# Kernel optimization log

Measured on AMD Instinct MI355X. Metric: run time of the kernel, lower is better.

Reference implementation:

```python
"""One inference step (DEPTH layers) of a hybrid causal decoder trunk, run for a prompt group and a sample group that share all weights.

Layer (macaron, pre-RMSNorm everywhere):
  x = x + 0.5 * SwiGLU_1(rmsnorm(x))
  h = rmsnorm(x); z = h @ w_in   (single combined projection; columns = [u_ssm | q | k | v | gate_a | gate_b])
  branch A: S5 diagonal complex SSM (64 groups of 16 channels, one 64-dim complex state per group, ZOH),
            y = Re(C state) + D u -> gelu -> sigmoid GLU -> w_proj_a
  branch B: dilated sliding-window attention, 3 head groups x 4 heads, (window, dilation) = (128,1),(512,4),(2048,16),
            QK-norm, ALiBi, keys gathered by stride; the 3 groups are mixed per head slot by their softmax denominators -> w_proj_b
  x = x + (sigmoid(gate_a) * A + sigmoid(gate_b) * B) @ w_out
  x = x + 0.5 * SwiGLU_2(rmsnorm(x))

Inputs:
  x_prompt (BATCH, SEQ, D_MODEL), x_sample (DEC_BATCH, DEC_SEQ, D_MODEL)
  state_ssm_re / state_ssm_im (DEPTH, DEC_BATCH, SSM_GROUPS, SSM_STATE)   S5 complex state (real / imag)
  cache_kv_w128  (DEPTH, DEC_BATCH, min(128, PAST_LEN), 2, HEADS_PER_GROUP, HEAD_DIM)   last rows of (k, v), group 0
  cache_kv_w512  (DEPTH, DEC_BATCH, min(512, PAST_LEN), 2, HEADS_PER_GROUP, HEAD_DIM)   group 1
  cache_kv_w2048 (DEPTH, DEC_BATCH, min(2048, PAST_LEN), 2, HEADS_PER_GROUP, HEAD_DIM)  group 2
  then the per-layer weights (leading DEPTH axis).

Returns the tuple
  (y_prompt (BATCH, SEQ, D_MODEL), y_sample (DEC_BATCH, DEC_SEQ, D_MODEL),
   prompt_ssm_re, prompt_ssm_im (DEPTH, BATCH, SSM_GROUPS, SSM_STATE),
   prompt_kv_w128/512/2048 (DEPTH, BATCH, min(W, SEQ), 2, HEADS_PER_GROUP, HEAD_DIM),
   sample_ssm_re, sample_ssm_im (DEPTH, DEC_BATCH, SSM_GROUPS, SSM_STATE),
   sample_kv_w128/512/2048 (DEPTH, DEC_BATCH, min(W, PAST_LEN), 2, HEADS_PER_GROUP, HEAD_DIM))
Keys are stored after QK-norm. Window buffers hold the most recent rows, oldest first.
"""
import math
import jax, jax.numpy as jnp
from jax import lax

D_MODEL = 1024
BATCH = 4
SEQ = 4096
DEPTH = 1
DEC_BATCH = 32
DEC_SEQ = 1
PAST_LEN = 16384

SSM_WIDTH = D_MODEL
SSM_GROUP = 16
SSM_GROUPS = SSM_WIDTH // SSM_GROUP
SSM_STATE = 64
SSM_CHUNK = 128
DT_MIN = 0.001
DT_MAX = 0.1
HEAD_DIM = 64
HEADS_PER_GROUP = 4
DIL_WINDOWS = (128, 512, 2048)
DIL_RATES = (1, 4, 16)
N_DIL_GROUPS = 3
ATTN_HEADS = N_DIL_GROUPS * HEADS_PER_GROUP
ATTN_WIDTH = ATTN_HEADS * HEAD_DIM
SLOT_WIDTH = HEADS_PER_GROUP * HEAD_DIM
Q_BLOCK = 128
ALIBI_MAX_EXP = 8.0
D_FF = 2816
RMS_EPS = 1e-6
IN_WIDTH = SSM_WIDTH + 3 * ATTN_WIDTH + 2 * D_MODEL


F32 = jnp.float32


def _rmsnorm(x, w):
    x32 = x.astype(F32)
    y = x32 * lax.rsqrt(jnp.mean(x32 * x32, axis=-1, keepdims=True) + RMS_EPS)
    return (y * w.astype(F32)).astype(x.dtype)


def _swiglu(h, w_gate, w_up, w_down):
    return (jax.nn.silu(h @ w_gate) * (h @ w_up)) @ w_down


def _cmul(ar, ai, br, bi):
    return ar * br - ai * bi, ar * bi + ai * br


def _scan_op(e1, e2):
    a1r, a1i, b1r, b1i = e1
    a2r, a2i, b2r, b2i = e2
    ar, ai = _cmul(a2r, a2i, a1r, a1i)
    br, bi = _cmul(a2r, a2i, b1r, b1i)
    return ar, ai, br + b2r, bi + b2i


def _s5_discretise(lambda_re, lambda_im, b_re, b_im, log_dt):
    lr = jnp.minimum(lambda_re.astype(F32), -1e-4)
    li = lambda_im.astype(F32)
    dt = jnp.exp(log_dt.astype(F32))[:, None]
    mag = jnp.exp(lr * dt)
    abar_re = mag * jnp.cos(li * dt)
    abar_im = mag * jnp.sin(li * dt)
    nr = abar_re - 1.0
    ni = abar_im
    den = lr * lr + li * li
    fr = (nr * lr + ni * li) / den
    fi = (ni * lr - nr * li) / den
    bbar_re, bbar_im = _cmul(fr[..., None], fi[..., None], b_re.astype(F32), b_im.astype(F32))
    return abar_re, abar_im, bbar_re, bbar_im


def _s5_scan(u, h0_re, h0_im, abar_re, abar_im, bbar_re, bbar_im, c_re, c_im):
    bt, length = u.shape[:2]
    chunk = SSM_CHUNK if length % SSM_CHUNK == 0 else length
    n_chunks = length // chunk
    uc = u.reshape(bt, n_chunks, chunk, SSM_GROUPS, SSM_GROUP).swapaxes(0, 1)
    a_shape = (bt, chunk, SSM_GROUPS, SSM_STATE)
    ar = jnp.broadcast_to(abar_re, a_shape)
    ai = jnp.broadcast_to(abar_im, a_shape)
    c_re32 = c_re.astype(F32)
    c_im32 = c_im.astype(F32)

    def step(carry, u_blk):
        hr, hi = carry
        br = jnp.einsum('btgc,gpc->btgp', u_blk, bbar_re)
        bi = jnp.einsum('btgc,gpc->btgp', u_blk, bbar_im)
        pr, pi, sr, si = lax.associative_scan(_scan_op, (ar, ai, br, bi), axis=1)
        xr = pr * hr[:, None] - pi * hi[:, None] + sr
        xi = pr * hi[:, None] + pi * hr[:, None] + si
        y = jnp.einsum('btgp,gkp->btgk', xr, c_re32) - jnp.einsum('btgp,gkp->btgk', xi, c_im32)
        return (xr[:, -1], xi[:, -1]), y

    (hr, hi), ys = lax.scan(step, (h0_re, h0_im), uc)
    return ys.swapaxes(0, 1).reshape(bt, length, SSM_WIDTH), hr, hi


def _dilated_attention(q, kv, q_pos, window, dilation, slopes):
    dist = jnp.arange(window // dilation + 1, dtype=jnp.int32) * dilation
    penalty = slopes[:, None] * dist.astype(F32)[None, :]

    def attend(q_blk, pos_blk):
        idx = pos_blk[:, None] - dist[None, :]
        valid = idx >= 0
        kv_g = jnp.take(kv, jnp.maximum(idx, 0), axis=1)
        s = jnp.einsum('bqhd,bqkhd->bhqk', q_blk, kv_g[:, :, :, 0], preferred_element_type=F32)
        s = s - penalty[None, :, None, :]
        s = jnp.where(valid[None, None], s, -jnp.inf)
        m = jnp.max(s, axis=-1, keepdims=True)
        p = jnp.exp(s - m)
        den = jnp.sum(p, axis=-1, keepdims=True)
        o = jnp.einsum('bhqk,bqkhd->bqhd', (p / den).astype(kv.dtype), kv_g[:, :, :, 1])
        lse = (m + jnp.log(den))[..., 0].transpose(0, 2, 1)
        return o, lse

    bt, lq = q.shape[:2]
    if lq % Q_BLOCK == 0 and lq > Q_BLOCK:
        nb = lq // Q_BLOCK
        qb = q.reshape(bt, nb, Q_BLOCK, HEADS_PER_GROUP, HEAD_DIM).swapaxes(0, 1)
        pb = q_pos.reshape(nb, Q_BLOCK)
        o, lse = lax.map(lambda a: attend(a[0], a[1]), (qb, pb))
        o = o.swapaxes(0, 1).reshape(bt, lq, HEADS_PER_GROUP, HEAD_DIM)
        lse = lse.swapaxes(0, 1).reshape(bt, lq, HEADS_PER_GROUP)
        return o, lse
    return attend(q, q_pos)


def _layer(x, h0_re, h0_im, kv_past, keep_rows, p, slopes):
    bt, length = x.shape[:2]
    x = x + 0.5 * _swiglu(_rmsnorm(x, p['ffn1_norm']), p['ffn1_w_gate'], p['ffn1_w_up'], p['ffn1_w_down'])
    h = _rmsnorm(x, p['mix_norm'])
    z = h @ p['w_in']
    cuts = [SSM_WIDTH, SSM_WIDTH + ATTN_WIDTH, SSM_WIDTH + 2 * ATTN_WIDTH,
            SSM_WIDTH + 3 * ATTN_WIDTH, SSM_WIDTH + 3 * ATTN_WIDTH + D_MODEL]
    u_a, q, k, v, g_a, g_b = jnp.split(z, cuts, axis=-1)

    abar_re, abar_im, bbar_re, bbar_im = _s5_discretise(
        p['ssm_lambda_re'], p['ssm_lambda_im'], p['ssm_b_re'], p['ssm_b_im'], p['ssm_log_dt'])
    u32 = u_a.astype(F32)
    y_ssm, hr, hi = _s5_scan(u32, h0_re.astype(F32), h0_im.astype(F32),
                             abar_re, abar_im, bbar_re, bbar_im, p['ssm_c_re'], p['ssm_c_im'])
    y_ssm = jax.nn.gelu(y_ssm + p['ssm_d'].astype(F32) * u32).astype(x.dtype)
    y_a = y_ssm * jax.nn.sigmoid(y_ssm @ p['w_glu'])

    hs = (bt, length, N_DIL_GROUPS, HEADS_PER_GROUP, HEAD_DIM)
    q = _rmsnorm(q.reshape(hs), p['q_gain']) * (HEAD_DIM ** -0.5)
    k = _rmsnorm(k.reshape(hs), p['k_gain'])
    kv_new = jnp.stack([k, v.reshape(hs)], axis=3)
    outs, lses, new_kv = [], [], []
    for g in range(N_DIL_GROUPS):
        kv_g = kv_new[:, :, g]
        if kv_past is None:
            kv_all = kv_g
            offset = 0
        else:
            kv_all = jnp.concatenate([kv_past[g].astype(kv_g.dtype), kv_g], axis=1)
            offset = kv_past[g].shape[1]
        pos = offset + jnp.arange(length, dtype=jnp.int32)
        o, lse = _dilated_attention(q[:, :, g], kv_all, pos, DIL_WINDOWS[g], DIL_RATES[g], slopes[g])
        outs.append(o)
        lses.append(lse)
        new_kv.append(kv_all[:, kv_all.shape[1] - keep_rows[g]:])
    mix_w = jax.nn.softmax(jnp.stack(lses, axis=0), axis=0)
    o_b = jnp.sum(mix_w[..., None] * jnp.stack(outs, axis=0).astype(F32), axis=0)
    o_b = o_b.astype(x.dtype).reshape(bt, length, SLOT_WIDTH)

    merged = jax.nn.sigmoid(g_a) * (y_a @ p['w_proj_a']) + jax.nn.sigmoid(g_b) * (o_b @ p['w_proj_b'])
    x = x + merged @ p['w_out']
    x = x + 0.5 * _swiglu(_rmsnorm(x, p['ffn2_norm']), p['ffn2_w_gate'], p['ffn2_w_up'], p['ffn2_w_down'])
    return x, hr.astype(h0_re.dtype), hi.astype(h0_im.dtype), new_kv


def setup_inputs(seed: int = 0) -> dict:
    key = jax.random.key(seed)
    ks = iter(jax.random.split(key, 40))
    nrm = lambda shape, s: jax.random.normal(next(ks), shape, F32) * s
    L = DEPTH
    inp = {}
    inp['x_prompt'] = nrm((BATCH, SEQ, D_MODEL), 1.0)
    inp['x_sample'] = nrm((DEC_BATCH, DEC_SEQ, D_MODEL), 1.0)
    inp['state_ssm_re'] = nrm((L, DEC_BATCH, SSM_GROUPS, SSM_STATE), 0.5)
    inp['state_ssm_im'] = nrm((L, DEC_BATCH, SSM_GROUPS, SSM_STATE), 0.5)
    for w in DIL_WINDOWS:
        inp['cache_kv_w%d' % w] = nrm((L, DEC_BATCH, min(w, PAST_LEN), 2, HEADS_PER_GROUP, HEAD_DIM), 1.0)
    inp['ffn1_norm'] = 1.0 + nrm((L, D_MODEL), 0.02)
    inp['ffn1_w_gate'] = nrm((L, D_MODEL, D_FF), D_MODEL ** -0.5)
    inp['ffn1_w_up'] = nrm((L, D_MODEL, D_FF), D_MODEL ** -0.5)
    inp['ffn1_w_down'] = nrm((L, D_FF, D_MODEL), D_FF ** -0.5)
    inp['mix_norm'] = 1.0 + nrm((L, D_MODEL), 0.02)
    inp['w_in'] = nrm((L, D_MODEL, IN_WIDTH), D_MODEL ** -0.5)
    inp['ssm_lambda_re'] = -0.5 + nrm((L, SSM_GROUPS, SSM_STATE), 0.01)
    inp['ssm_lambda_im'] = jnp.pi * jnp.arange(SSM_STATE, dtype=F32) + nrm((L, SSM_GROUPS, SSM_STATE), 0.01)
    inp['ssm_b_re'] = nrm((L, SSM_GROUPS, SSM_STATE, SSM_GROUP), (2 * SSM_GROUP) ** -0.5)
    inp['ssm_b_im'] = nrm((L, SSM_GROUPS, SSM_STATE, SSM_GROUP), (2 * SSM_GROUP) ** -0.5)
    inp['ssm_c_re'] = nrm((L, SSM_GROUPS, SSM_GROUP, SSM_STATE), SSM_STATE ** -0.5)
    inp['ssm_c_im'] = nrm((L, SSM_GROUPS, SSM_GROUP, SSM_STATE), SSM_STATE ** -0.5)
    inp['ssm_d'] = nrm((L, SSM_WIDTH), 1.0)
    inp['ssm_log_dt'] = jax.random.uniform(next(ks), (L, SSM_GROUPS), F32,
                                           minval=math.log(DT_MIN), maxval=math.log(DT_MAX))
    inp['w_glu'] = nrm((L, SSM_WIDTH, SSM_WIDTH), SSM_WIDTH ** -0.5)
    inp['q_gain'] = 1.0 + nrm((L, HEAD_DIM), 0.02)
    inp['k_gain'] = 1.0 + nrm((L, HEAD_DIM), 0.02)
    inp['w_proj_a'] = nrm((L, SSM_WIDTH, D_MODEL), SSM_WIDTH ** -0.5)
    inp['w_proj_b'] = nrm((L, SLOT_WIDTH, D_MODEL), SLOT_WIDTH ** -0.5)
    inp['w_out'] = nrm((L, D_MODEL, D_MODEL), D_MODEL ** -0.5)
    inp['ffn2_norm'] = 1.0 + nrm((L, D_MODEL), 0.02)
    inp['ffn2_w_gate'] = nrm((L, D_MODEL, D_FF), D_MODEL ** -0.5)
    inp['ffn2_w_up'] = nrm((L, D_MODEL, D_FF), D_MODEL ** -0.5)
    inp['ffn2_w_down'] = nrm((L, D_FF, D_MODEL), D_FF ** -0.5)
    return inp


def reference(x_prompt, x_sample, state_ssm_re, state_ssm_im, cache_kv_w128, cache_kv_w512, cache_kv_w2048,
              ffn1_norm, ffn1_w_gate, ffn1_w_up, ffn1_w_down, mix_norm, w_in,
              ssm_lambda_re, ssm_lambda_im, ssm_b_re, ssm_b_im, ssm_c_re, ssm_c_im, ssm_d, ssm_log_dt,
              w_glu, q_gain, k_gain, w_proj_a, w_proj_b, w_out,
              ffn2_norm, ffn2_w_gate, ffn2_w_up, ffn2_w_down):
    slopes = jnp.exp2(-ALIBI_MAX_EXP * jnp.arange(1, ATTN_HEADS + 1, dtype=F32) / ATTN_HEADS)
    slopes = slopes.reshape(N_DIL_GROUPS, HEADS_PER_GROUP)
    yp, ys = x_prompt, x_sample
    p_re, p_im, s_re, s_im = [], [], [], []
    p_kv = [[], [], []]
    s_kv = [[], [], []]
    for l in range(DEPTH):
        p = dict(ffn1_norm=ffn1_norm[l], ffn1_w_gate=ffn1_w_gate[l], ffn1_w_up=ffn1_w_up[l],
                 ffn1_w_down=ffn1_w_down[l], mix_norm=mix_norm[l], w_in=w_in[l],
                 ssm_lambda_re=ssm_lambda_re[l], ssm_lambda_im=ssm_lambda_im[l],
                 ssm_b_re=ssm_b_re[l], ssm_b_im=ssm_b_im[l], ssm_c_re=ssm_c_re[l], ssm_c_im=ssm_c_im[l],
                 ssm_d=ssm_d[l], ssm_log_dt=ssm_log_dt[l], w_glu=w_glu[l], q_gain=q_gain[l], k_gain=k_gain[l],
                 w_proj_a=w_proj_a[l], w_proj_b=w_proj_b[l], w_out=w_out[l],
                 ffn2_norm=ffn2_norm[l], ffn2_w_gate=ffn2_w_gate[l], ffn2_w_up=ffn2_w_up[l],
                 ffn2_w_down=ffn2_w_down[l])
        h0 = jnp.zeros((yp.shape[0], SSM_GROUPS, SSM_STATE), yp.dtype)
        keep_p = tuple(min(w, yp.shape[1]) for w in DIL_WINDOWS)
        yp, hr, hi, kvp = _layer(yp, h0, h0, None, keep_p, p, slopes)
        past = (cache_kv_w128[l], cache_kv_w512[l], cache_kv_w2048[l])
        keep_s = tuple(c.shape[1] for c in past)
        ys, sr, si, kvs = _layer(ys, state_ssm_re[l], state_ssm_im[l], past, keep_s, p, slopes)
        p_re.append(hr)
        p_im.append(hi)
        s_re.append(sr)
        s_im.append(si)
        for g in range(N_DIL_GROUPS):
            p_kv[g].append(kvp[g])
            s_kv[g].append(kvs[g])
    return (yp, ys,
            jnp.stack(p_re), jnp.stack(p_im),
            jnp.stack(p_kv[0]), jnp.stack(p_kv[1]), jnp.stack(p_kv[2]),
            jnp.stack(s_re), jnp.stack(s_im),
            jnp.stack(s_kv[0]), jnp.stack(s_kv[1]), jnp.stack(s_kv[2]))
```

## Files before the change

kernel.hip:

```cpp
#include <hip/hip_runtime.h>
#include <cstdio>
#include <cstdint>

#define LAS __attribute__((address_space(3)))
#define GAS __attribute__((address_space(1)))
typedef unsigned short bf16;
typedef short bf16x8 __attribute__((ext_vector_type(8)));
typedef short s16x4 __attribute__((ext_vector_type(4)));
typedef float f32x2 __attribute__((ext_vector_type(2)));
typedef float f32x4 __attribute__((ext_vector_type(4)));
typedef float f32x16 __attribute__((ext_vector_type(16)));
typedef unsigned u32x2 __attribute__((ext_vector_type(2)));
typedef unsigned u32x4 __attribute__((ext_vector_type(4)));

constexpr int DM = 1024, NBATCH = 4, SEQ = 4096, MPR = NBATCH * SEQ, NSMP = 32, MP = MPR + 256, FF = 2816, NIN = 5376;
constexpr int NG = 64, GC = 16, NPS = 64, CH = 32, NCH = SEQ / CH;
constexpr int HD = 64, AW = 768, SW = 256;
constexpr float RMS_EPS = 1e-6f;
constexpr int NWAVES = 8;

constexpr size_t O_YP = 0, O_YS = O_YP + (size_t)MPR * DM, O_PSR = O_YS + (size_t)NSMP * DM, O_PSI = O_PSR + 4 * 64 * 64,
                 O_PKV0 = O_PSI + 4 * 64 * 64, O_PKV1 = O_PKV0 + (size_t)4 * 128 * 512, O_PKV2 = O_PKV1 + (size_t)4 * 512 * 512,
                 O_SSR = O_PKV2 + (size_t)4 * 2048 * 512, O_SSI = O_SSR + 32 * 64 * 64, O_SKV0 = O_SSI + 32 * 64 * 64,
                 O_SKV1 = O_SKV0 + (size_t)32 * 128 * 512, O_SKV2 = O_SKV1 + (size_t)32 * 512 * 512, O_END = O_SKV2 + (size_t)32 * 2048 * 512;

constexpr size_t MiB = 1u << 20;
constexpr size_t WS_CTL = 0, CTL_ZERO_BYTES = 1 * MiB;
constexpr size_t WS_WGU1 = 1 * MiB;
constexpr size_t WS_WD1  = 12 * MiB;
constexpr size_t WS_WIN  = 18 * MiB;
constexpr size_t WS_WGLU = 29 * MiB, WS_WPA = 31 * MiB, WS_WOUT = 33 * MiB;
constexpr size_t WS_WPB  = 35 * MiB;
constexpr size_t WS_WGU2 = 36 * MiB, WS_WD2 = 47 * MiB;
constexpr size_t WS_KT   = 53 * MiB;
constexpr size_t KT_STRIDE = 47 * 512;
constexpr size_t WS_BH   = 55 * MiB;
constexpr size_t WS_W1T  = 63 * MiB;
constexpr size_t WS_SSMP = 72 * MiB;
constexpr size_t SSMP_A32 = 0, SSMP_A1 = 64 * 64 * 2 * 4, SSMP_BB = 2 * 64 * 64 * 2 * 4;
constexpr size_t WS_XBF  = 73 * MiB;
constexpr size_t WS_SS0  = 106 * MiB;
constexpr size_t WS_SSP  = 107 * MiB;
constexpr size_t WS_HID  = 109 * MiB;
constexpr size_t WS_OG   = WS_HID;
constexpr size_t WS_LSE  = WS_HID + 48 * MiB;
constexpr size_t WS_YA   = WS_HID + 49 * MiB;
constexpr size_t WS_XR   = 199 * MiB;
constexpr size_t WS_U    = 264 * MiB;
constexpr size_t WS_HS   = 296 * MiB;
constexpr size_t WS_SST  = 304 * MiB;
constexpr size_t WS_Q    = 320 * MiB, WS_K = 345 * MiB, WS_V = 370 * MiB;
constexpr size_t WS_TB   = WS_Q;
constexpr size_t WS_GA   = 395 * MiB, WS_GB = 428 * MiB;
constexpr size_t WS_YSM  = 461 * MiB;
constexpr size_t WS_OB   = 494 * MiB;
constexpr size_t WS_US   = 503 * MiB;
constexpr size_t WS_END  = 504 * MiB;
constexpr size_t WS_SSPS = WS_US + 384 * 1024;
static_assert(WS_U + (size_t)NG * 512 * 512 * 2 <= WS_HS && WS_HS + (size_t)NG * 512 * 128 * 2 <= WS_SST && WS_SST + (size_t)NG * 512 * 128 * 4 <= WS_Q, "ws map 0");
static_assert(WS_BH + (size_t)NG * 512 * 128 * 2 <= WS_W1T && WS_OG + (size_t)3 * MPR * SW * 4 <= WS_LSE && WS_LSE + (size_t)3 * MPR * 16 <= WS_YA && WS_US + (size_t)NSMP * DM * 4 <= WS_END, "ws map 00");
static_assert(WS_HID + (size_t)MP * FF * 2 <= WS_XR && WS_YA + (size_t)MP * DM * 2 <= WS_XR && WS_XR + (size_t)MP * DM * 4 <= WS_U, "ws map");
static_assert(WS_Q + (size_t)MP * AW * 2 <= WS_K && WS_V + (size_t)MP * AW * 2 <= WS_GA && WS_TB + (size_t)MP * DM * 2 <= WS_V, "ws map 2");
static_assert(WS_GA + (size_t)MP * DM * 2 <= WS_GB && WS_GB + (size_t)MP * DM * 2 <= WS_YSM && WS_YSM + (size_t)MP * DM * 2 <= WS_OB && WS_OB + (size_t)MP * SW * 2 <= WS_US, "ws map 3");
static_assert(WS_XBF + (size_t)MP * DM * 2 <= WS_SS0 && WS_SS0 + (size_t)MP * 4 <= WS_SSP && WS_SSP + (size_t)MP * 64 <= WS_HID, "ws map 4");
static_assert(WS_KT + 64 * KT_STRIDE <= WS_BH && WS_W1T + 64 * 128 * 1024 + 256 * 1024 <= WS_SSMP, "ws map 5");

constexpr int CW_BAR = 4096;

constexpr int RING_BYTES = 131072;
constexpr int LDSCTL_OFF = RING_BYTES, MISC_OFF = LDSCTL_OFF + 320;
constexpr int LDS_BYTES = 147456;

typedef GAS unsigned gu32;
#define LDS_WAIT() asm volatile("s_waitcnt lgkmcnt(0)" ::: "memory")
#define VM_WAIT() asm volatile("s_waitcnt vmcnt(0)" ::: "memory")
__device__ __forceinline__ unsigned f2bf(float f) { unsigned u = __builtin_bit_cast(unsigned, f); return (u + 0x7fffu + ((u >> 16) & 1u)) >> 16; }
__device__ __forceinline__ unsigned pk2(float lo, float hi) { return f2bf(lo) | (f2bf(hi) << 16); }
__device__ __forceinline__ float bf2f(unsigned short b) { return __builtin_bit_cast(float, (unsigned)b << 16); }
__device__ __forceinline__ float bflo(unsigned w) { return __builtin_bit_cast(float, w << 16); }
__device__ __forceinline__ float bfhi(unsigned w) { return __builtin_bit_cast(float, w & 0xffff0000u); }
typedef __bf16 bf16x2_t __attribute__((ext_vector_type(2)));
__device__ __forceinline__ unsigned cvt_pk_bf16(float lo, float hi) { const f32x2 v = {lo, hi}; const bf16x2_t b = __builtin_convertvector(v, bf16x2_t); return __builtin_bit_cast(unsigned, b); }
__device__ __forceinline__ float fast_rcp(float x) { return __builtin_amdgcn_rcpf(x); }
__device__ __forceinline__ float fast_exp2(float x) { return __builtin_amdgcn_exp2f(x); }
__device__ __forceinline__ float sigmoidf_(float x) { return fast_rcp(1.0f + fast_exp2(-1.4426950408889634f * x)); }
__device__ __forceinline__ float gelu_tanh(float x) {
    const float u = 0.7978845608028654f * (x + 0.044715f * x * x * x);
    return x * sigmoidf_(2.0f * u);
}

#define XB_TMO      128
#define XB_XCNT(j)  (256  + 64 * (j))
#define XB_XSUB(j)  (1280 + 64 * (j))
#define XB_XGEN(j)  (2304 + 64 * (j))
#define XB_TOP      3328
#define XB_TOPGEN   3392
#define XCD_BAR_WORDS 3456
#define XB_SPIN_CAP (1u << 18)
__device__ __forceinline__ unsigned xb_ld(unsigned* p)              { return __hip_atomic_load(p, __ATOMIC_RELAXED, __HIP_MEMORY_SCOPE_AGENT); }
__device__ __forceinline__ unsigned xb_add(unsigned* p, unsigned v) { return __hip_atomic_fetch_add(p, v, __ATOMIC_RELAXED, __HIP_MEMORY_SCOPE_AGENT); }
__device__ __forceinline__ unsigned xb_xcc_id() { return (unsigned)__builtin_amdgcn_s_getreg((3 << 11) | 20) & 0xFu; }
#define XB_SPIN(cond, bar) do { unsigned _sp = 0; while (cond) { __builtin_amdgcn_s_sleep(1); \
    if ((++_sp & 255u) == 0u) { if (xb_ld(&(bar)[XB_TMO])) break; if (_sp > XB_SPIN_CAP) { atomicAdd(&(bar)[XB_TMO], 1u); break; } } } } while (0)
struct XcdBarrier { unsigned* bar; unsigned x; volatile LAS unsigned* st; };
__device__ __forceinline__ XcdBarrier xcd_barrier_post(unsigned* bar, volatile LAS unsigned* st) {
    XcdBarrier b; b.bar = bar; b.x = xb_xcc_id(); b.st = st;
    if (threadIdx.x == 0) (void)xb_add(&bar[XB_XCNT(b.x)], 1u);
    return b;
}
__device__ __forceinline__ void xcd_barrier_complete(unsigned* bar, unsigned x, unsigned& nloc, unsigned& nx) {
    const unsigned G = gridDim.x * gridDim.y * gridDim.z;
    unsigned sum, cnt, mine, sp = 0u;
    for (;;) {
        sum = 0u; cnt = 0u; mine = 0u;
#pragma unroll
        for (unsigned j = 0; j < 16; ++j) { const unsigned c = xb_ld(&bar[XB_XCNT(j)]); sum += c; cnt += (c > 0u) ? 1u : 0u; mine = (j == x) ? c : mine; }
        if (sum == G) break;
        __builtin_amdgcn_s_sleep(1);
        if ((++sp & 255u) == 0u) { if (xb_ld(&bar[XB_TMO])) break; if (sp > XB_SPIN_CAP) { atomicAdd(&bar[XB_TMO], 1u); break; } }
    }
    nloc = mine > 0u ? mine : 1u; nx = cnt > 0u ? cnt : 1u;
}
__device__ __forceinline__ void xcd_barrier(const XcdBarrier& b) {
    asm volatile("s_waitcnt vmcnt(0)" ::: "memory");
    __syncthreads();
    if (threadIdx.x == 0) {
        unsigned* bar = b.bar;
        __builtin_amdgcn_s_waitcnt(0);
        unsigned nloc = b.st[0], nx = b.st[1];
        if (nloc == 0u) { xcd_barrier_complete(bar, b.x, nloc, nx); b.st[0] = nloc; b.st[1] = nx; }
        const unsigned old = xb_add(&bar[XB_XSUB(b.x)], 1u);
        const unsigned gen = old / nloc;
        if (old + 1u == (gen + 1u) * nloc) {
            __builtin_amdgcn_fence(__ATOMIC_RELEASE, "agent");
            asm volatile("s_waitcnt vmcnt(0)" ::: "memory");
            const unsigned og = xb_add(&bar[XB_TOP], 1u);
            const unsigned tg = og / nx;
            if (og + 1u == (tg + 1u) * nx) xb_add(&bar[XB_TOPGEN], 1u);
            else XB_SPIN(xb_ld(&bar[XB_TOPGEN]) == tg, bar);
            __builtin_amdgcn_fence(__ATOMIC_ACQUIRE, "agent");
            xb_add(&bar[XB_XGEN(b.x)], 1u);
            asm volatile("s_waitcnt vmcnt(0)" ::: "memory");
        } else {
            XB_SPIN(xb_ld(&bar[XB_XGEN(b.x)]) == gen, bar);
            __builtin_amdgcn_fence(__ATOMIC_ACQUIRE, "agent");
            asm volatile("s_waitcnt vmcnt(0)" ::: "memory");
        }
    }
    __syncthreads();
}

namespace ge {
constexpr int BM = 256, BK = 64, HALF = 128, HTB = HALF * BK * 2;
__host__ __device__ __forceinline__ int lds_byte(int r, int c) { const int st = (r >> 4) * 2 + (c >> 5), rr = r & 15, cc = c & 31, ob = rr * 64 + cc * 2; return st * 1024 + (ob ^ (((ob >> 9) & 1) << 5)); }
__host__ __device__ __forceinline__ void stage_rc(int b, int& R, int& C) { const int st = b / 1024, sb = b % 1024, swz = sb ^ (((sb >> 9) & 1) << 5); R = (st >> 1) * 16 + swz / 64; C = (st & 1) * 32 + (swz % 64) / 2; }
__host__ __device__ __forceinline__ int perm32(int rho) { const int n = rho >> 4, i = rho & 15; return 8 * (i >> 2) + 4 * n + (i & 3); }

struct Seg { const char* A; const char* B; int nt, flags, geo, pm, pn, aux, bjmask; };
struct GeoDesc { int lda, ldb, toep, bdup; };

template <class Epi, class Sched, int NGEO, bool DRAIN = false>
__device__ __forceinline__ void gemm_phase(LAS unsigned char* lds, const Sched& S, const Epi& E, const GeoDesc (&gd)[NGEO]) {
    const int tid = threadIdx.x, wid = __builtin_amdgcn_readfirstlane(tid >> 6), lane = tid & 63, wr = wid >> 2, wc = wid & 3, fr = lane & 15, fq = lane >> 4;
    unsigned vA[NGEO][2], vB[NGEO][2]; int kstB[NGEO], hsA[NGEO], hsB[NGEO];
#pragma unroll
    for (int g = 0; g < NGEO; ++g) {
#pragma unroll
        for (int i = 0; i < 2; ++i) { int R, C; stage_rc(tid * 16 + i * 8192, R, C); const int Rb = (R & ~31) + perm32(R & 31);
            vA[g][i] = (unsigned)(R * gd[g].lda + C * 2);
            vB[g][i] = gd[g].toep ? (unsigned)((((Rb >> 4) - (C >> 4) + 15) * 256 + (Rb & 15) * 16 + (C & 15)) * 2) : (unsigned)(Rb * gd[g].ldb + C * 2); }
        kstB[g] = gd[g].toep ? -2048 : 128; hsA[g] = HALF * gd[g].lda; hsB[g] = gd[g].toep ? 4096 : (gd[g].bdup ? 0 : HALF * gd[g].ldb);
    }
    const unsigned ldsw = (unsigned)wid * 1024u;
    const int aoff = lds_byte(wr * 64 + fr, fq * 8), boff = lds_byte(wc * 32 + fr, fq * 8);
#define GE_SA(b, h) (((b) * 2 + (h)) * HTB)
#define GE_SB(b, h) ((4 + (b) * 2 + (h)) * HTB)
#define GE_VA(g, i) (NGEO == 1 ? vA[0][i] : ((g) ? vA[NGEO - 1][i] : vA[0][i]))
#define GE_VB(g, i) (NGEO == 1 ? vB[0][i] : ((g) ? vB[NGEO - 1][i] : vB[0][i]))
#define GE_KSB(g) (NGEO == 1 ? kstB[0] : ((g) ? kstB[NGEO - 1] : kstB[0]))
#define GE_HSA(g) (NGEO == 1 ? hsA[0] : ((g) ? hsA[NGEO - 1] : hsA[0]))
#define GE_HSB(g) (NGEO == 1 ? hsB[0] : ((g) ? hsB[NGEO - 1] : hsB[0]))
#define GE_STAGE(bufoff, gbase, v0, v1) do { \
        __builtin_amdgcn_global_load_lds((const unsigned*)((const char*)(gbase) + (v0)), (LAS unsigned*)(lds + (bufoff) + ldsw), 16, 0, 0); \
        __builtin_amdgcn_global_load_lds((const unsigned*)((const char*)(gbase) + (v1)), (LAS unsigned*)(lds + (bufoff) + ldsw + 8192), 16, 0, 0); } while (0)
#define GE_STAGE_A(bufoff, gbase, g) GE_STAGE(bufoff, gbase, GE_VA(g, 0), GE_VA(g, 1))
#define GE_STAGE_B(bufoff, gbase, g) GE_STAGE(bufoff, gbase, GE_VB(g, 0), GE_VB(g, 1))
#define GE_LDA(dst, b, h) do { _Pragma("unroll") for (int m = 0; m < 4; ++m) _Pragma("unroll") for (int k = 0; k < 2; ++k) dst[m][k] = *(const LAS bf16x8*)(lds + GE_SA(b, h) + aoff + m * 2048 + k * 1024); } while (0)
#define GE_LDB(dst, b, h) do { _Pragma("unroll") for (int n = 0; n < 2; ++n) _Pragma("unroll") for (int k = 0; k < 2; ++k) dst[n][k] = *(const LAS bf16x8*)(lds + GE_SB(b, h) + boff + n * 2048 + k * 1024); } while (0)
#define GE_MMA(ai, bj, At, Bt) do { __builtin_amdgcn_s_setprio(1); _Pragma("unroll") for (int m = 0; m < 4; ++m) _Pragma("unroll") for (int n = 0; n < 2; ++n) _Pragma("unroll") for (int k = 0; k < 2; ++k) \
        acc[ai][bj][m][n] = __builtin_amdgcn_mfma_f32_16x16x32_bf16(Bt[n][k], At[m][k], acc[ai][bj][m][n], 0, 0, 0); __builtin_amdgcn_s_setprio(0); } while (0)
#define GE_WAIT_V(n) asm volatile("s_waitcnt vmcnt(" #n ")" ::: "memory")
#define GE_WAIT_L(n) asm volatile("s_waitcnt lgkmcnt(" #n ")" ::: "memory")
#define GE_BAR __builtin_amdgcn_s_barrier()
#define GE_SCHED __builtin_amdgcn_sched_barrier(0)
    Seg cur, nxt; int si = 0;
    if (!S.seg(0, cur)) return;
    f32x4 acc[2][2][4][2];
#pragma unroll
    for (int a = 0; a < 2; ++a)
#pragma unroll
        for (int b = 0; b < 2; ++b)
#pragma unroll
            for (int m = 0; m < 4; ++m)
#pragma unroll
                for (int n = 0; n < 2; ++n) acc[a][b][m][n] = (f32x4){0.f, 0.f, 0.f, 0.f};
    bf16x8 At[4][2], B0[2][2], B1[2][2];
    const char* cA = cur.A; const char* cB = cur.B; int cg = cur.geo;
    {
        GE_STAGE_B(GE_SB(0, 0), cB, cg); GE_STAGE_B(GE_SB(0, 1), cB + GE_HSB(cg), cg); GE_STAGE_A(GE_SA(0, 0), cA, cg); GE_STAGE_A(GE_SA(0, 1), cA + GE_HSA(cg), cg);
        if (wr == 1) GE_BAR;
        GE_WAIT_V(2); GE_BAR;
        GE_STAGE_B(GE_SB(1, 0), cB + GE_KSB(cg), cg); GE_STAGE_A(GE_SA(1, 0), cA + 128, cg); GE_STAGE_B(GE_SB(1, 1), cB + GE_HSB(cg) + GE_KSB(cg), cg);
        GE_WAIT_V(6); GE_BAR;
    }
    for (;;) {
        const bool has_next = S.seg(si + 1, nxt);
        const char* nA = has_next ? nxt.A : cA; const char* nB = has_next ? nxt.B : cB; const int ng = has_next ? nxt.geo : cg;
        const int nt = cur.nt;
        for (int t = 0; t < nt; t += 2) {
            const bool last = (t == nt - 2);
            const int g2 = last ? ng : cg;
            const char* a1 = cA + (size_t)(t + 1) * 128;
            const char* a2 = last ? nA : cA + (size_t)(t + 2) * 128;
            const char* b2 = last ? nB : cB + (long)(t + 2) * GE_KSB(cg);
            const char* a3 = a2 + 128; const char* b3 = b2 + GE_KSB(g2);
            GE_LDB(B0, 0, 0); GE_LDB(B1, 0, 1); GE_SCHED; GE_LDA(At, 0, 0); GE_STAGE_A(GE_SA(1, 1), a1 + GE_HSA(cg), cg);
            GE_WAIT_V(8); GE_WAIT_L(0); GE_BAR; GE_MMA(0, 0, At, B0); GE_MMA(0, 1, At, B1); GE_BAR; GE_SCHED;
            GE_LDA(At, 0, 1); GE_STAGE_B(GE_SB(0, 0), b2, g2); GE_STAGE_B(GE_SB(0, 1), b2 + GE_HSB(g2), g2); GE_STAGE_A(GE_SA(0, 0), a2, g2);
            GE_WAIT_V(8); GE_WAIT_L(0); GE_BAR; GE_MMA(1, 0, At, B0); GE_MMA(1, 1, At, B1); GE_BAR; GE_SCHED;
            GE_LDB(B0, 1, 0); GE_LDB(B1, 1, 1); GE_SCHED; GE_LDA(At, 1, 0); GE_STAGE_A(GE_SA(0, 1), a2 + GE_HSA(g2), g2);
            GE_WAIT_V(8); GE_WAIT_L(0); GE_BAR; GE_MMA(0, 0, At, B0); GE_MMA(0, 1, At, B1); GE_BAR; GE_SCHED;
            GE_LDA(At, 1, 1); GE_STAGE_B(GE_SB(1, 0), b3, g2); GE_STAGE_B(GE_SB(1, 1), b3 + GE_HSB(g2), g2); GE_STAGE_A(GE_SA(1, 0), a3, g2);
            GE_WAIT_V(8); GE_WAIT_L(0); GE_BAR; GE_MMA(1, 0, At, B0); GE_MMA(1, 1, At, B1); GE_BAR; GE_SCHED;
        }
        const bool epi = (cur.flags & 1) != 0;
        if (epi) {
            if (wr == 0) GE_BAR;
            if (!(DRAIN && !has_next)) E.template run<2, 4>(acc, cur, wr, wc, fr, fq);
        }
        if (!has_next) break;
        if (epi) {
#pragma unroll
            for (int a = 0; a < 2; ++a)
#pragma unroll
                for (int b = 0; b < 2; ++b)
#pragma unroll
                    for (int m = 0; m < 4; ++m)
#pragma unroll
                        for (int n = 0; n < 2; ++n) acc[a][b][m][n] = (f32x4){0.f, 0.f, 0.f, 0.f};
        }
        cur = nxt; cA = nA; cB = nB; cg = ng; ++si;
        if (epi) { if (wr == 1) GE_BAR; }
    }
    GE_WAIT_V(0);
    GE_BAR;
    if constexpr (DRAIN) E.drain(acc, cur, wr, wc, fr, fq, lds);
#undef GE_SA
#undef GE_SB
#undef GE_VA
#undef GE_VB
#undef GE_KSB
#undef GE_HSA
#undef GE_HSB
#undef GE_STAGE
#undef GE_STAGE_A
#undef GE_STAGE_B
#undef GE_LDA
#undef GE_LDB
#undef GE_MMA
#undef GE_WAIT_V
#undef GE_WAIT_L
#undef GE_BAR
#undef GE_SCHED
}

struct StdSched {
    const char* A; const char* B; size_t atile, btile; int nM, nN, nt, nwg, G, c;
    __device__ void init(const void* A_, int lda, const void* B_, int ldb, int M, int N, int K, int G_, int c_) {
        A = (const char*)A_; B = (const char*)B_; atile = (size_t)BM * lda; btile = (size_t)BM * ldb; nM = M / BM; nN = N / BM; nt = K / BK; nwg = nM * nN; G = G_; c = c_; }
    __device__ __forceinline__ bool seg(int i, Seg& s) const {
        const long L = (long)i * G + c; if (L >= nwg) return false;
        int wgid = (int)L; { const int q = nwg / 8, r = nwg % 8, xcd = wgid % 8, off = wgid / 8; wgid = (xcd < r ? xcd * (q + 1) : r * (q + 1) + (xcd - r) * q) + off; }
        const int nig = 4 * nN, gid = wgid / nig, fm = gid * 4, gsz = (nM - fm) < 4 ? (nM - fm) : 4;
        const int pm = fm + ((wgid % nig) % gsz), pn = (wgid % nig) / gsz;
        s.A = A + (size_t)pm * atile; s.B = B + (size_t)pn * btile; s.nt = nt; s.flags = 1; s.geo = 0; s.pm = pm; s.pn = pn; s.aux = i; s.bjmask = 3; return true;
    }
};
}

struct Args { const float* in[31]; float* out; unsigned char* ws; int ph_lo, ph_hi; };
struct Frame {
    LAS unsigned char* lds;
    int tid, lane, wave, G, bid;
    const Args* a;
    float* out;
    unsigned char* ws;
};
#define FIN(k) (F.a->in[k])
__device__ __forceinline__ float wave_sum(float v) {
#pragma unroll
    for (int o = 1; o < 64; o <<= 1) v += __shfl_xor(v, o);
    return v;
}
__device__ __forceinline__ float wave_max(float v) {
#pragma unroll
    for (int o = 1; o < 64; o <<= 1) v = fmaxf(v, __shfl_xor(v, o));
    return v;
}

constexpr int KVR0 = 32 * 127, KVR1 = KVR0 + 32 * 511, KVNR = KVR1 + 32 * 2047;
constexpr int BGW_P0 = 9, BGW_T = 24, BGW_XS = 4, BGW_XA = 5;
constexpr int BGW_S2 = 6, BGW_S7 = 4, BGW_S8 = 5, BGW_S9 = 4, BGW_S11 = 6, BG_NF = 224;
constexpr int BGO_P0 = 0, BGO_P1 = BGO_P0 + 256 * BGW_P0, BGO_P3 = BGO_P1 + 128 * BGW_T, BGO_XS = BGO_P3 + 192 * BGW_T, BGO_XA = BGO_XS + 128 * BGW_XS,
              BGO_P10 = BGO_XA + 128 * BGW_XA, BGO_S2 = BGO_P10 + 128 * BGW_T, BGO_S7 = BGO_S2 + BG_NF * BGW_S2, BGO_S8 = BGO_S7 + BG_NF * BGW_S7,
              BGO_S9 = BGO_S8 + BG_NF * BGW_S8, BGO_S11 = BGO_S9 + BG_NF * BGW_S9, BGW_TOT = BGO_S11 + BG_NF * BGW_S11;
__device__ __forceinline__ void kv_row_ptrs(Frame& F, int rho, const GAS f32x4*& src, GAS f32x4*& dst) {
    const int g = rho < KVR0 ? 0 : (rho < KVR1 ? 1 : 2);
    const int e = rho - (g == 0 ? 0 : (g == 1 ? KVR0 : KVR1)), Wm1 = (128 << (2 * g)) - 1, sb = e / Wm1, rr = e - sb * Wm1;
    const size_t ro = ((size_t)sb * (Wm1 + 1) + rr) * 128;
    src = (const GAS f32x4*)FIN(4 + g) + ro + 128; dst = (GAS f32x4*)(F.out + (g == 0 ? O_SKV0 : g == 1 ? O_SKV1 : O_SKV2)) + ro;
}
__device__ __forceinline__ void bg_copy(Frame& F, int wlo, int whi, int rank, int nw) {
    const int r_lo = (int)((long)KVNR * wlo / BGW_TOT), r_hi = (int)((long)KVNR * whi / BGW_TOT);
    for (int r0 = r_lo + 8 * rank; r0 < r_hi; r0 += 8 * nw) {
        f32x4 t[16]; GAS f32x4* dp[8];
#pragma unroll
        for (int k = 0; k < 8; ++k) { const int rho = (r0 + k < r_hi) ? r0 + k : r_lo; const GAS f32x4* sp; kv_row_ptrs(F, rho, sp, dp[k]); if (r0 + k >= r_hi) dp[k] = nullptr;
            t[2 * k] = __builtin_nontemporal_load(sp + F.lane); t[2 * k + 1] = __builtin_nontemporal_load(sp + 64 + F.lane); }
#pragma unroll
        for (int k = 0; k < 8; ++k) if (dp[k]) { __builtin_nontemporal_store(t[2 * k], dp[k] + F.lane); __builtin_nontemporal_store(t[2 * k + 1], dp[k] + 64 + F.lane); }
    }
}


__device__ __forceinline__ void p0_transpose_item(const float* W, int K, int N, bf16* WT, int drow0, LAS float* scr, int k0, int n0, const float* scale, int lane) {
    float wv[32];
#pragma unroll
    for (int i = 0; i < 32; ++i) { const int kk = 2 * i + (lane >> 5); wv[i] = __builtin_nontemporal_load(W + (size_t)(k0 + kk) * N + n0 + (lane & 31)); }
    if (scale) {
#pragma unroll
        for (int i = 0; i < 32; ++i) wv[i] *= scale[k0 + 2 * i + (lane >> 5)];
    }
#pragma unroll
    for (int i = 0; i < 32; ++i) scr[(2 * i + (lane >> 5)) * 33 + (lane & 31)] = wv[i];
    LDS_WAIT(); asm volatile("" ::: "memory");
    const int c = lane & 7;
#pragma unroll
    for (int j = 0; j < 4; ++j) { const int n = (lane >> 3) + 8 * j; const LAS float* s = scr + (8 * c) * 33 + n;
        u32x4 o; o.x = pk2(s[0 * 33], s[1 * 33]); o.y = pk2(s[2 * 33], s[3 * 33]); o.z = pk2(s[4 * 33], s[5 * 33]); o.w = pk2(s[6 * 33], s[7 * 33]);
        *(GAS u32x4*)(WT + (size_t)(drow0 + n) * K + k0 + 8 * c) = o; }
    LDS_WAIT(); asm volatile("" ::: "memory");
}
__device__ __forceinline__ int rmap_ident(int n0) { return n0; }
__device__ __forceinline__ int rmap_gate(int n0) { return 256 * (n0 >> 7) + (n0 & 127); }
__device__ __forceinline__ int rmap_up(int n0) { return 256 * (n0 >> 7) + 128 + (n0 & 127); }
__device__ __forceinline__ int rmap_win(int n0) { const int cl = n0 & 255; return (n0 & ~255) + 128 * ((cl & 63) >> 5) + 32 * (cl >> 6); }

__device__ __forceinline__ void sincos_rev(float r, float& s, float& c) {
    const float q = rintf(4.0f * r); const float f = r - 0.25f * q;
    const float x = f * 6.283185307179586f, z = x * x;
    const float sp = x + x * z * (-1.6666654611e-1f + z * (8.3321608736e-3f + z * (-1.9515295891e-4f)));
    const float cp = 1.0f - 0.5f * z + z * z * (4.166664568298827e-2f + z * (-1.388731625493765e-3f + z * 2.443315711809948e-5f));
    const int qi = ((int)q) & 3;
    s = (qi == 0) ? sp : (qi == 1) ? cp : (qi == 2) ? -sp : -cp;
    c = (qi == 0) ? cp : (qi == 1) ? -sp : (qi == 2) ? -cp : sp;
}
struct SsmP { float a, rb, fr, fi; };
__device__ __forceinline__ SsmP ssm_param(const Frame& F, int g, int p) {
    const float lr = fminf(FIN(13)[g * 64 + p], -1e-4f), li = FIN(14)[g * 64 + p];
    const float dt = __expf(FIN(20)[g]);
    SsmP o; o.a = lr * dt; const float b = li * dt; o.rb = b * 0.15915494309189535f;
    float s, c; sincos_rev(o.rb, s, c);
    const float a = o.a;
    const float em1 = (fabsf(a) < 0.1f) ? a * (1.0f + a * (0.5f + a * (0.16666667f + a * (0.041666668f + a * (0.0083333338f + a * 0.0013888889f))))) : (__expf(a) - 1.0f);
    float sh, chh; sincos_rev(0.5f * o.rb, sh, chh);
    const float cm1 = -2.0f * sh * sh;
    const float nr = em1 * c + cm1, ni = (em1 + 1.0f) * s;
    const float den = lr * lr + li * li;
    o.fr = (nr * lr + ni * li) / den; o.fi = (ni * lr - nr * li) / den;
    return o;
}
__device__ __forceinline__ void ssm_pow(const SsmP& P, int k, float& re, float& im) {
    const float mag = __expf(P.a * (float)k); float s, c; sincos_rev(P.rb * (float)k, s, c); re = mag * c; im = mag * s;
}
__device__ __forceinline__ void p0_ssm_task(const Frame& F, int g, int j, LAS float* scr) {
    const int lane = F.lane, p = lane;
    const SsmP P = ssm_param(F, g, p);
    const float* bre = FIN(15) + (size_t)(g * 64 + p) * 16; const float* bim = FIN(16) + (size_t)(g * 64 + p) * 16;
    float bbr[16], bbi[16];
#pragma unroll
    for (int c = 0; c < 16; ++c) { const float br = bre[c], bi = bim[c]; bbr[c] = P.fr * br - P.fi * bi; bbi[c] = P.fr * bi + P.fi * br; }
    bf16* KT = (bf16*)(F.ws + WS_KT) + (size_t)g * (KT_STRIDE / 2);
    bf16* BH = (bf16*)(F.ws + WS_BH) + (size_t)g * 512 * 128;
    bf16* W1T = (bf16*)(F.ws + WS_W1T) + (size_t)g * 128 * 512;
    { float ar, ai; ssm_pow(P, j, ar, ai);
#pragma unroll
      for (int c = 0; c < 16; ++c) { scr[p * 16 + c] = ar * bbr[c] - ai * bbi[c]; scr[1024 + p * 16 + c] = ar * bbi[c] + ai * bbr[c]; }
      LDS_WAIT(); asm volatile("" ::: "memory");
      const int co = lane >> 2, ci = 4 * (lane & 3);
      const float* cre = FIN(17) + (size_t)(g * 16 + co) * 64; const float* cim = FIN(18) + (size_t)(g * 16 + co) * 64;
      f32x4 acc = (f32x4){0.f, 0.f, 0.f, 0.f};
      for (int pp = 0; pp < 64; ++pp) { const float cr = cre[pp], cii = cim[pp];
          const f32x4 er = *(const LAS f32x4*)(scr + pp * 16 + ci), ei = *(const LAS f32x4*)(scr + 1024 + pp * 16 + ci);
          acc += cr * er - cii * ei; }
      if (j == 0) { const float dv = FIN(19)[g * 16 + co];
#pragma unroll
          for (int k = 0; k < 4; ++k) if (ci + k == co) acc[k] += dv; }
      u32x2 o; o.x = pk2(acc[0], acc[1]); o.y = pk2(acc[2], acc[3]);
      *(GAS u32x2*)(KT + (size_t)(j + 15) * 256 + co * 16 + ci) = o;
      LDS_WAIT(); asm volatile("" ::: "memory");
    }
    { float ar, ai; ssm_pow(P, j + 1, ar, ai);
#pragma unroll 4
      for (int co = 0; co < 16; ++co) { const float cr = FIN(17)[(size_t)(g * 16 + co) * 64 + p], cii = FIN(18)[(size_t)(g * 16 + co) * 64 + p];
          bf16* row = BH + (size_t)(j * 16 + co) * 128;
          row[p] = (bf16)f2bf(cr * ar - cii * ai); row[64 + p] = (bf16)f2bf(-(cr * ai + cii * ar)); }
    }
    { float ar, ai; ssm_pow(P, 31 - j, ar, ai);
      u32x4 r0, r1, i0, i1; float er[16], ei[16];
#pragma unroll
      for (int c = 0; c < 16; ++c) { er[c] = ar * bbr[c] - ai * bbi[c]; ei[c] = ar * bbi[c] + ai * bbr[c]; }
      r0.x = pk2(er[0], er[1]); r0.y = pk2(er[2], er[3]); r0.z = pk2(er[4], er[5]); r0.w = pk2(er[6], er[7]);
      r1.x = pk2(er[8], er[9]); r1.y = pk2(er[10], er[11]); r1.z = pk2(er[12], er[13]); r1.w = pk2(er[14], er[15]);
      i0.x = pk2(ei[0], ei[1]); i0.y = pk2(ei[2], ei[3]); i0.z = pk2(ei[4], ei[5]); i0.w = pk2(ei[6], ei[7]);
      i1.x = pk2(ei[8], ei[9]); i1.y = pk2(ei[10], ei[11]); i1.z = pk2(ei[12], ei[13]); i1.w = pk2(ei[14], ei[15]);
      GAS u32x4* wr_ = (GAS u32x4*)(W1T + (size_t)p * 512 + j * 16); wr_[0] = r0; wr_[1] = r1;
      GAS u32x4* wi_ = (GAS u32x4*)(W1T + (size_t)(64 + p) * 512 + j * 16); wi_[0] = i0; wi_[1] = i1;
    }
    if (j == 0) {
        for (int q = lane; q < 480; q += 64) ((GAS u32x4*)KT)[q] = (u32x4){0u, 0u, 0u, 0u};
        float* sp = (float*)(F.ws + WS_SSMP);
        float ar, ai; ssm_pow(P, 32, ar, ai);
        sp[SSMP_A32 / 4 + (g * 64 + p) * 2] = ar; sp[SSMP_A32 / 4 + (g * 64 + p) * 2 + 1] = ai;
        ssm_pow(P, 1, ar, ai);
        sp[SSMP_A1 / 4 + (g * 64 + p) * 2] = ar; sp[SSMP_A1 / 4 + (g * 64 + p) * 2 + 1] = ai;
#pragma unroll
        for (int c = 0; c < 16; ++c) { sp[SSMP_BB / 4 + ((size_t)(g * 64 + p) * 16 + c) * 2] = bbr[c]; sp[SSMP_BB / 4 + ((size_t)(g * 64 + p) * 16 + c) * 2 + 1] = bbi[c]; }
    }
}
__device__ __forceinline__ void p0_prologue(Frame& F) {
    LAS float* scr = (LAS float*)(F.lds + F.wave * 16384);
    const int gw = F.bid * NWAVES + F.wave, NGW = F.G * NWAVES;
    constexpr int I_G = (DM / 64) * (FF / 32), I_D = (FF / 64) * (DM / 32), I_IN = (DM / 64) * (NIN / 32), I_SQ = (DM / 64) * (DM / 32), I_PB = (SW / 64) * (DM / 32);
    constexpr int NITEMS = 4 * I_G + 2 * I_D + I_IN + 3 * I_SQ + I_PB;
    for (int it = gw; it < NITEMS; it += NGW) {
        int r = it;
#define TR_ITEM(cnt, W_, K_, N_, WT_, rmap, scale_) if (r < (cnt)) { const int nblk = (N_) / 32, kb = r / nblk, nb = r % nblk; \
            p0_transpose_item(W_, K_, N_, (bf16*)(F.ws + (WT_)), rmap(32 * nb), scr, 64 * kb, 32 * nb, scale_, F.lane); continue; } r -= (cnt);
        TR_ITEM(I_G, FIN(8), DM, FF, WS_WGU1, rmap_gate, FIN(7))
        TR_ITEM(I_G, FIN(9), DM, FF, WS_WGU1, rmap_up, FIN(7))
        TR_ITEM(I_D, FIN(10), FF, DM, WS_WD1, rmap_ident, nullptr)
        TR_ITEM(I_IN, FIN(12), DM, NIN, WS_WIN, rmap_win, FIN(11))
        TR_ITEM(I_SQ, FIN(21), DM, DM, WS_WGLU, rmap_ident, nullptr)
        TR_ITEM(I_SQ, FIN(24), DM, DM, WS_WPA, rmap_ident, nullptr)
        TR_ITEM(I_SQ, FIN(26), DM, DM, WS_WOUT, rmap_ident, nullptr)
        TR_ITEM(I_PB, FIN(25), SW, DM, WS_WPB, rmap_ident, nullptr)
        TR_ITEM(I_G, FIN(28), DM, FF, WS_WGU2, rmap_gate, FIN(27))
        TR_ITEM(I_G, FIN(29), DM, FF, WS_WGU2, rmap_up, FIN(27))
        TR_ITEM(I_D, FIN(30), FF, DM, WS_WD2, rmap_ident, nullptr)
#undef TR_ITEM
    }
    {
        bf16* XB = (bf16*)(F.ws + WS_XBF); float* SS0 = (float*)(F.ws + WS_SS0);
        for (int m0 = 2 * gw; m0 < MPR + NSMP; m0 += 2 * NGW) {
            f32x4 v[2][4];
#pragma unroll
            for (int r = 0; r < 2; ++r) { const int m = m0 + r; const float* xrow = (m < MPR) ? FIN(0) + (size_t)m * DM : FIN(1) + (size_t)(m - MPR) * DM;
                const GAS f32x4* xr = (const GAS f32x4*)xrow + F.lane;
#pragma unroll
                for (int j = 0; j < 4; ++j) v[r][j] = __builtin_nontemporal_load(xr + 64 * j); }
#pragma unroll
            for (int r = 0; r < 2; ++r) { const int m = m0 + r; float s = 0.f;
#pragma unroll
                for (int j = 0; j < 4; ++j) s += (v[r][j].x * v[r][j].x + v[r][j].y * v[r][j].y) + (v[r][j].z * v[r][j].z + v[r][j].w * v[r][j].w);
                s = wave_sum(s);
                GAS u32x2* o8 = (GAS u32x2*)(XB + (size_t)m * DM) + F.lane;
#pragma unroll
                for (int j = 0; j < 4; ++j) { u32x2 o; o.x = pk2(v[r][j].x, v[r][j].y); o.y = pk2(v[r][j].z, v[r][j].w); o8[64 * j] = o; }
                if (F.lane == 0) SS0[m] = s; }
        }
    }
    for (int t = gw; t < NG * 32; t += NGW) p0_ssm_task(F, t >> 5, t & 31, scr);
    if (F.G == 256) bg_copy(F, BGO_P0 + F.bid * BGW_P0, BGO_P0 + (F.bid + 1) * BGW_P0, F.wave, NWAVES);
    else bg_copy(F, (int)((long)BGW_TOT * F.bid / F.G), (int)((long)BGW_TOT * (F.bid + 1) / F.G), F.wave, NWAVES);
}


typedef f32x4 AccT[2][2][4][2];
__device__ __forceinline__ float rsq(float x) { return __builtin_amdgcn_rsqf(x); }
__device__ __forceinline__ float row_rstd16(const float* ssp, int row) {
    const GAS f32x4* p = (const GAS f32x4*)(ssp + (size_t)row * 16);
    const f32x4 a = p[0], b = p[1], c = p[2], d = p[3];
    const float s = ((a.x + a.y) + (a.z + a.w)) + ((b.x + b.y) + (b.z + b.w)) + ((c.x + c.y) + (c.z + c.w)) + ((d.x + d.y) + (d.z + d.w));
    return rsq(s * (1.0f / DM) + RMS_EPS);
}
__device__ __forceinline__ u32x4 pack8(const f32x4& a, const f32x4& b) { u32x4 w; w.x = cvt_pk_bf16(a[0], a[1]); w.y = cvt_pk_bf16(a[2], a[3]); w.z = cvt_pk_bf16(b[0], b[1]); w.w = cvt_pk_bf16(b[2], b[3]); return w; }
__device__ __forceinline__ void unpack8(const u32x4 w, f32x4& a, f32x4& b) { a = (f32x4){bflo(w.x), bfhi(w.x), bflo(w.y), bfhi(w.y)}; b = (f32x4){bflo(w.z), bfhi(w.z), bflo(w.w), bfhi(w.w)}; }

constexpr int RSTAB_OFF = 131584, RSTAB_S_OFF = RSTAB_OFF + 8 * 1024;
static_assert(RSTAB_S_OFF + 128 <= LDS_BYTES && RSTAB_OFF >= MISC_OFF + 128, "LDS map");
template <class Sched> __device__ __forceinline__ void fill_rstd(Frame& F, const Sched& S, const float* ss, int npart) {
    LAS float* tab = (LAS float*)(F.lds + RSTAB_OFF); LAS float* tabs = (LAS float*)(F.lds + RSTAB_S_OFF);
    ge::Seg sg;
    for (int i = 0; i < 8 && S.seg(i, sg); ++i) if (F.tid < 256) { const int row = sg.pm * 256 + F.tid;
        tab[i * 256 + F.tid] = (npart == 1) ? rsq(ss[row] * (1.0f / DM) + RMS_EPS) : row_rstd16(ss, row); }
    if (F.tid < NSMP) { const int row = MPR + F.tid; float r;
        if (npart == 1) r = rsq(ss[row] * (1.0f / DM) + RMS_EPS);
        else { const GAS f32x4* pp = (const GAS f32x4*)((const float*)(F.ws + WS_SSPS) + F.tid * 32); float sm = 0.f;
#pragma unroll
            for (int k = 0; k < 8; ++k) { const f32x4 v = pp[k]; sm += (v.x + v.y) + (v.z + v.w); }
            r = rsq(sm * (1.0f / DM) + RMS_EPS); }
        tabs[F.tid] = r; }
    __syncthreads();
}
struct EpiGateUp {
    const LAS float* rs; bf16* HID;
    template <int AI_N = 2, int M_N = 4> __device__ __forceinline__ void run(const AccT& acc, const ge::Seg& u, int wr, int wc, int fr, int fq) const {
        const int row0 = u.pm * 256 + wr * 64 + fr, col0 = u.pn * 128 + wc * 32 + 8 * fq; const LAS float* rp = rs + u.aux * 256 + wr * 64 + fr;
        float rv[AI_N][M_N];
#pragma unroll
        for (int ai = 0; ai < AI_N; ++ai)
#pragma unroll
            for (int m = 0; m < M_N; ++m) rv[ai][m] = rp[ai * 128 + m * 16];
#pragma unroll
        for (int ai = 0; ai < AI_N; ++ai)
#pragma unroll
            for (int m = 0; m < M_N; ++m) { const int row = row0 + ai * 128 + m * 16; const float rstd = rv[ai][m];
                f32x4 h[2];
#pragma unroll
                for (int n = 0; n < 2; ++n)
#pragma unroll
                    for (int i = 0; i < 4; ++i) { const float g = acc[ai][0][m][n][i] * rstd, up = acc[ai][1][m][n][i] * rstd; h[n][i] = g * sigmoidf_(g) * up; }
                *(GAS u32x4*)(HID + (size_t)row * FF + col0) = pack8(h[0], h[1]); }
    }
};
template <bool FINAL> struct EpiResid {
    float alpha; bf16* xb; float* ssp; float* out; float* ssps;
    template <int AI_N = 2, int M_N = 4> __device__ __forceinline__ void run(const AccT& acc, const ge::Seg& u, int wr, int wc, int fr, int fq) const {
        const int row0 = u.pm * 256 + wr * 64 + fr, col0 = u.pn * 256 + wc * 32 + 8 * fq;
#pragma unroll
        for (int ai = 0; ai < AI_N; ++ai) {
            u32x4 bw[M_N][2];
#pragma unroll
            for (int m = 0; m < M_N; ++m)
#pragma unroll
                for (int bj = 0; bj < 2; ++bj) bw[m][bj] = *(const GAS u32x4*)(xb + (size_t)(row0 + ai * 128 + m * 16) * DM + col0 + bj * 128);
#pragma unroll
            for (int m = 0; m < M_N; ++m) { const int row = row0 + ai * 128 + m * 16; float sq = 0.f;
                const size_t doff = (row < MPR) ? O_YP + (size_t)row * DM : O_YS + (size_t)(row - MPR) * DM;
#pragma unroll
                for (int bj = 0; bj < 2; ++bj) if ((u.bjmask >> bj) & 1) { const size_t off = (size_t)row * DM + col0 + bj * 128;
                    f32x4 b0, b1; unpack8(bw[m][bj], b0, b1);
                    const f32x4 o0 = b0 + alpha * acc[ai][bj][m][0], o1 = b1 + alpha * acc[ai][bj][m][1];
                    if (FINAL) { *(GAS f32x4*)(out + doff + col0 + bj * 128) = o0; *(GAS f32x4*)(out + doff + col0 + bj * 128 + 4) = o1; }
                    else { *(GAS u32x4*)(xb + off) = pack8(o0, o1);
                        sq += (o0[0] * o0[0] + o0[1] * o0[1]) + (o0[2] * o0[2] + o0[3] * o0[3]) + (o1[0] * o1[0] + o1[1] * o1[1]) + (o1[2] * o1[2] + o1[3] * o1[3]); } }
                if (!FINAL) { sq += __shfl_xor(sq, 16); sq += __shfl_xor(sq, 32);
                    if (fq == 0) { if (u.bjmask == 3) ssp[(size_t)row * 16 + u.pn * 4 + wc] = sq; else ssps[(size_t)(row - MPR) * 32 + u.pn * 8 + wc * 2 + (u.bjmask >> 1)] = sq; } } }
        }
    }
};
struct EpiWin {
    const LAS float* rs; bf16 *U, *Q, *K, *V, *GA, *GB; float* US; const float *qg, *kg; float* out;
    __device__ __forceinline__ float* kvdst(int grp, int row, int which) const {
        const int W = 128 << (2 * grp);
        if (row < MPR) { const int b = row >> 12, t = row & 4095; if (t < SEQ - W) return nullptr;
            return out + (grp == 0 ? O_PKV0 : grp == 1 ? O_PKV1 : O_PKV2) + ((size_t)(b * W + t - (SEQ - W)) * 2 + which) * 256; }
        const int sb = row - MPR; return out + (grp == 0 ? O_SKV0 : grp == 1 ? O_SKV1 : O_SKV2) + ((size_t)(sb * W + W - 1) * 2 + which) * 256;
    }
    template <int AI_N = 2, int M_N = 4> __device__ __forceinline__ void run(const AccT& acc, const ge::Seg& u, int wr, int wc, int fr, int fq) const {
        const int row0 = u.pm * 256 + wr * 64 + fr, pn = u.pn, cl0 = 64 * wc + 8 * fq; const LAS float* rp = rs + u.aux * 256 + wr * 64 + fr;
        float rv[AI_N][M_N];
#pragma unroll
        for (int ai = 0; ai < AI_N; ++ai)
#pragma unroll
            for (int m = 0; m < M_N; ++m) rv[ai][m] = rp[ai * 128 + m * 16];
        f32x4 gn[2][2];
        if (pn >= 4 && pn < 10) { const float* gp = (pn < 7) ? qg : kg; const float sc = (pn < 7) ? 0.125f : 1.0f;
#pragma unroll
            for (int bj = 0; bj < 2; ++bj) { gn[bj][0] = *(const GAS f32x4*)(gp + 32 * bj + 8 * fq) * sc; gn[bj][1] = *(const GAS f32x4*)(gp + 32 * bj + 8 * fq + 4) * sc; } }
#pragma unroll
        for (int ai = 0; ai < AI_N; ++ai)
#pragma unroll
            for (int m = 0; m < M_N; ++m) { const int row = row0 + ai * 128 + m * 16;
                const float rstd = rv[ai][m];
                f32x4 v[2][2];
#pragma unroll
                for (int bj = 0; bj < 2; ++bj)
#pragma unroll
                    for (int n = 0; n < 2; ++n) v[bj][n] = acc[ai][bj][m][n] * rstd;
                if (pn < 4) {
#pragma unroll
                    for (int bj = 0; bj < 2; ++bj) { const int c = 256 * pn + cl0 + 32 * bj, g = c >> 4, c0 = c & 15;
                        if (row < MPR) { const int b = row >> 12, t = row & 4095; *(GAS u32x4*)(U + ((size_t)((g * 4 + b) * SEQ + t)) * 16 + c0) = pack8(v[bj][0], v[bj][1]); }
                        else { float* d = US + (size_t)(row - MPR) * DM + c; *(GAS f32x4*)d = v[bj][0]; *(GAS f32x4*)(d + 4) = v[bj][1]; } }
                } else if (pn < 10) {
                    const bool isq = pn < 7; const int grp = isq ? pn - 4 : pn - 7;
                    float sq = 0.f;
#pragma unroll
                    for (int bj = 0; bj < 2; ++bj)
#pragma unroll
                        for (int n = 0; n < 2; ++n) sq += (v[bj][n][0] * v[bj][n][0] + v[bj][n][1] * v[bj][n][1]) + (v[bj][n][2] * v[bj][n][2] + v[bj][n][3] * v[bj][n][3]);
                    sq += __shfl_xor(sq, 16); sq += __shfl_xor(sq, 32);
                    const float r = rsq(sq * (1.0f / HD) + RMS_EPS);
                    float* kd = isq ? nullptr : kvdst(grp, row, 0);
#pragma unroll
                    for (int bj = 0; bj < 2; ++bj) { const int d0 = 32 * bj + 8 * fq;
                        const f32x4 o0 = v[bj][0] * r * gn[bj][0], o1 = v[bj][1] * r * gn[bj][1];
                        *(GAS u32x4*)((isq ? Q : K) + (size_t)row * AW + grp * 256 + wc * 64 + d0) = pack8(o0, o1);
                        if (kd) { *(GAS f32x4*)(kd + wc * 64 + d0) = o0; *(GAS f32x4*)(kd + wc * 64 + d0 + 4) = o1; } }
                } else if (pn < 13) {
                    const int grp = pn - 10; float* vd = kvdst(grp, row, 1);
#pragma unroll
                    for (int bj = 0; bj < 2; ++bj) { const int d0 = 32 * bj + 8 * fq;
                        *(GAS u32x4*)(V + (size_t)row * AW + grp * 256 + wc * 64 + d0) = pack8(v[bj][0], v[bj][1]);
                        if (vd) { *(GAS f32x4*)(vd + wc * 64 + d0) = v[bj][0]; *(GAS f32x4*)(vd + wc * 64 + d0 + 4) = v[bj][1]; } }
                } else {
                    bf16* G = pn < 17 ? GA : GB; const int cb = 256 * (pn < 17 ? pn - 13 : pn - 17);
#pragma unroll
                    for (int bj = 0; bj < 2; ++bj) { f32x4 s0, s1;
#pragma unroll
                        for (int i = 0; i < 4; ++i) { s0[i] = sigmoidf_(v[bj][0][i]); s1[i] = sigmoidf_(v[bj][1][i]); }
                        *(GAS u32x4*)(G + (size_t)row * DM + cb + cl0 + 32 * bj) = pack8(s0, s1); }
                } }
    }
};
struct EpiState {
    float* SST;
    template <int AI_N = 2, int M_N = 4> __device__ __forceinline__ void run(const AccT& acc, const ge::Seg& u, int wr, int wc, int fr, int fq) const {
        const int r0 = u.pm * 256 + wr * 64 + fr;
#pragma unroll
        for (int ai = 0; ai < AI_N; ++ai)
#pragma unroll
            for (int m = 0; m < M_N; ++m) { float* d = SST + ((size_t)u.aux * 512 + r0 + ai * 128 + m * 16) * 128 + wc * 32 + 8 * fq;
                *(GAS f32x4*)d = acc[ai][0][m][0]; *(GAS f32x4*)(d + 4) = acc[ai][0][m][1]; }
    }
};
struct EpiStateLds {
    template <int AI_N = 2, int M_N = 4> __device__ __forceinline__ void run(const AccT&, const ge::Seg&, int, int, int, int) const {}
    __device__ __forceinline__ void drain(const AccT& acc, const ge::Seg&, int wr, int wc, int fr, int fq, LAS unsigned char* lds) const {
#pragma unroll
        for (int ai = 0; ai < 2; ++ai)
#pragma unroll
            for (int m = 0; m < 4; ++m) { const int row = ai * 128 + wr * 64 + m * 16 + fr, sl = (wc * 32 + 8 * fq) ^ (8 * fr);
                LAS float* d = (LAS float*)lds + row * 128 + sl; *(LAS f32x4*)d = acc[ai][0][m][0]; *(LAS f32x4*)(d + 4) = acc[ai][0][m][1]; }
    }
};
struct EpiSsmY {
    bf16* YS;
    template <int AI_N = 2, int M_N = 4> __device__ __forceinline__ void run(const AccT& acc, const ge::Seg& u, int wr, int wc, int fr, int fq) const {
        const int g = u.aux, r0 = u.pm * 256 + wr * 64 + fr;
#pragma unroll
        for (int ai = 0; ai < AI_N; ++ai)
#pragma unroll
            for (int m = 0; m < M_N; ++m) { const int r = r0 + ai * 128 + m * 16, b = r >> 7, chunk = r & 127;
#pragma unroll
                for (int bj = 0; bj < 2; ++bj) { const int slot = 128 * bj + 32 * wc + 8 * fq, tp = 16 * u.pn + (slot >> 4), co0 = slot & 15;
                    f32x4 y0 = acc[ai][bj][m][0], y1 = acc[ai][bj][m][1];
#pragma unroll
                    for (int i = 0; i < 4; ++i) { y0[i] = gelu_tanh(y0[i]); y1[i] = gelu_tanh(y1[i]); }
                    const size_t tok = (size_t)b * SEQ + chunk * CH + tp;
                    *(GAS u32x4*)(YS + tok * DM + g * 16 + co0) = pack8(y0, y1); } }
    }
};
template <int MODE> struct EpiElem {
    const bf16* P; const bf16* Q2; bf16* O;
    template <int AI_N = 2, int M_N = 4> __device__ __forceinline__ void run(const AccT& acc, const ge::Seg& u, int wr, int wc, int fr, int fq) const {
        const int row0 = u.pm * 256 + wr * 64 + fr, col0 = u.pn * 256 + wc * 32 + 8 * fq;
#pragma unroll
        for (int ai = 0; ai < AI_N; ++ai) {
            u32x4 pw[M_N][2], qw[M_N][2];
#pragma unroll
            for (int m = 0; m < M_N; ++m)
#pragma unroll
                for (int bj = 0; bj < 2; ++bj) if ((u.bjmask >> bj) & 1) { const size_t off = (size_t)(row0 + ai * 128 + m * 16) * DM + col0 + bj * 128;
                    pw[m][bj] = *(const GAS u32x4*)(P + off); if (MODE == 2) qw[m][bj] = *(const GAS u32x4*)(Q2 + off); }
#pragma unroll
            for (int m = 0; m < M_N; ++m)
#pragma unroll
                for (int bj = 0; bj < 2; ++bj) if ((u.bjmask >> bj) & 1) { const size_t off = (size_t)(row0 + ai * 128 + m * 16) * DM + col0 + bj * 128;
                    f32x4 p0, p1; unpack8(pw[m][bj], p0, p1);
                    f32x4 o0, o1; const f32x4 a0 = acc[ai][bj][m][0], a1 = acc[ai][bj][m][1];
                    if (MODE == 0) {
#pragma unroll
                        for (int i = 0; i < 4; ++i) { o0[i] = p0[i] * sigmoidf_(a0[i]); o1[i] = p1[i] * sigmoidf_(a1[i]); }
                    } else if (MODE == 1) { o0 = p0 * a0; o1 = p1 * a1; }
                    else { f32x4 q0, q1; unpack8(qw[m][bj], q0, q1); o0 = p0 * a0 + q0; o1 = p1 * a1 + q1; }
                    *(GAS u32x4*)(O + off) = pack8(o0, o1); }
        }
    }
};

template <class Epi>
__device__ __forceinline__ void skinny_unit(LAS unsigned char* lds, const bf16* A, int lda, const bf16* Bt, int ldb, int K, const Epi& E, int pn, int wc, int bjmask) {
    const int tid = threadIdx.x, w = __builtin_amdgcn_readfirstlane(tid >> 6), lane = tid & 63, fr = lane & 15, fq = lane >> 4;
    const int kw = K / 8, k00 = w * kw;
    f32x4 acc[2][2][2];
#pragma unroll
    for (int b = 0; b < 2; ++b)
#pragma unroll
        for (int m = 0; m < 2; ++m)
#pragma unroll
            for (int n = 0; n < 2; ++n) acc[b][m][n] = (f32x4){0.f, 0.f, 0.f, 0.f};
    const bf16* Ar = A + (size_t)(MPR + fr) * lda + k00 + 8 * fq;
    const bf16* Br = Bt + (size_t)(pn * 256 + 32 * wc + 8 * (fr >> 2) + (fr & 3)) * ldb + k00 + 8 * fq;
#pragma unroll 4
    for (int ks = 0; ks < kw; ks += 32) {
        bf16x8 a[2];
#pragma unroll
        for (int m = 0; m < 2; ++m) a[m] = *(const GAS bf16x8*)(Ar + (size_t)(16 * m) * lda + ks);
#pragma unroll
        for (int b = 0; b < 2; ++b) if ((bjmask >> b) & 1) {
#pragma unroll
            for (int n = 0; n < 2; ++n) { const bf16x8 bf = *(const GAS bf16x8*)(Br + (size_t)(128 * b + 4 * n) * ldb + ks);
#pragma unroll
                for (int m = 0; m < 2; ++m) acc[b][m][n] = __builtin_amdgcn_mfma_f32_16x16x32_bf16(bf, a[m], acc[b][m][n], 0, 0, 0); } }
    }
    LAS f32x4* T = (LAS f32x4*)lds;
#define SK_WR(slot) do { _Pragma("unroll") for (int b = 0; b < 2; ++b) _Pragma("unroll") for (int m = 0; m < 2; ++m) _Pragma("unroll") for (int n = 0; n < 2; ++n) T[(slot) * 512 + (((b * 2 + m) * 2 + n) * 64) + lane] = acc[b][m][n]; } while (0)
#define SK_ADD(slot) do { _Pragma("unroll") for (int b = 0; b < 2; ++b) _Pragma("unroll") for (int m = 0; m < 2; ++m) _Pragma("unroll") for (int n = 0; n < 2; ++n) acc[b][m][n] = acc[b][m][n] + T[(slot) * 512 + (((b * 2 + m) * 2 + n) * 64) + lane]; } while (0)
    if (w >= 4) SK_WR(w - 4);
    __syncthreads();
    if (w < 4) SK_ADD(w);
    if (w == 2 || w == 3) SK_WR(4 + (w - 2));
    __syncthreads();
    if (w < 2) SK_ADD(4 + w);
    if (w == 1) SK_WR(6);
    __syncthreads();
    if (w == 0) {
        SK_ADD(6);
        AccT o;
#pragma unroll
        for (int b = 0; b < 2; ++b)
#pragma unroll
            for (int m = 0; m < 2; ++m)
#pragma unroll
                for (int n = 0; n < 2; ++n) o[0][b][m][n] = acc[b][m][n];
        ge::Seg u; u.A = nullptr; u.B = nullptr; u.nt = 0; u.flags = 1; u.geo = 0; u.pm = MPR / 256; u.pn = pn; u.aux = 0; u.bjmask = bjmask;
        E.template run<1, 2>(o, u, 0, wc, fr, fq);
    }
#undef SK_WR
#undef SK_ADD
    __syncthreads();
}
template <bool SPLIT, class Epi>
__device__ __forceinline__ void skinny_phase(Frame& F, const void* A, int lda, const void* Bt, int ldb, int N, int K, const Epi& E) {
    const int nS = SPLIT ? N / 32 : N / 64;
    for (int j = F.G - 1 - F.bid; j < nS; j += F.G) {
        if (SPLIT) skinny_unit(F.lds, (const bf16*)A, lda, (const bf16*)Bt, ldb, K, E, j >> 3, (j >> 1) & 3, 1 << (j & 1));
        else skinny_unit(F.lds, (const bf16*)A, lda, (const bf16*)Bt, ldb, K, E, j >> 2, j & 3, 3); }
}

struct StateSched {
    const char* U; const char* W1T; int G, c;
    __device__ __forceinline__ bool seg(int i, ge::Seg& s) const {
        const int un = i * G + c; if (un >= 128) return false;
        const int g = un >> 1, pm = un & 1;
        s.A = U + ((size_t)g * 512 + 256 * pm) * 1024; s.B = W1T + (size_t)g * 128 * 1024; s.nt = 8; s.flags = 1; s.geo = 0; s.pm = pm; s.pn = 0; s.aux = g; s.bjmask = 3; return true;
    }
};
struct SsmYSched {
    const char* HS; const char* BH; const char* U; const char* KT; int G, c;
    __device__ __forceinline__ bool seg(int i, ge::Seg& s) const {
        const int un = (i >> 1) * G + c; if (un >= 256) return false;
        const int g = un >> 2, pm = (un >> 1) & 1, pn = un & 1;
        s.pm = pm; s.pn = pn; s.aux = g; s.bjmask = 3;
        if ((i & 1) == 0) { s.A = HS + ((size_t)g * 512 + 256 * pm) * 256; s.B = BH + ((size_t)g * 512 + 256 * pn) * 256; s.nt = 2; s.flags = 0; s.geo = 0; }
        else { s.A = U + ((size_t)g * 512 + 256 * pm) * 1024; s.B = KT + (size_t)g * KT_STRIDE + (size_t)(16 * pn) * 512; s.nt = 4 * (pn + 1); s.flags = 1; s.geo = 1; }
        return true;
    }
};

struct SsmYSchedB {
    const char* HS; const char* BH; const char* U; const char* KT; int c;
    __device__ __forceinline__ bool seg(int i, ge::Seg& s) const {
        if (i >= 4) return false;
        const int g = c >> 1, pm = c & 1, pn = i >> 1;
        s.pm = pm; s.pn = pn; s.aux = g; s.bjmask = 3;
        if ((i & 1) == 0) { s.A = HS + ((size_t)g * 512 + 256 * pm) * 256; s.B = BH + ((size_t)g * 512 + 256 * pn) * 256; s.nt = 2; s.flags = 0; s.geo = 0; }
        else { s.A = U + ((size_t)g * 512 + 256 * pm) * 1024; s.B = KT + (size_t)g * KT_STRIDE + (size_t)(16 * pn) * 512; s.nt = 4 * (pn + 1); s.flags = 1; s.geo = 1; }
        return true;
    }
};

constexpr int ATT_RB = 144;
constexpr int ATT_K = 0, ATT_V = 384 * ATT_RB;
constexpr float LOG2E = 1.4426950408889634f, LN2 = 0.6931471805599453f;
__device__ __forceinline__ float alibi_slope(int g, int hc) { return exp2f(-8.0f * (float)(4 * g + hc + 1) / 12.0f); }
__device__ __forceinline__ void attn_item(Frame& F, int it) {
    const int g = it >> 8, rem = it & 255, b = rem >> 6, hc = (rem >> 4) & 3, idx = rem & 15;
    const int dsh = 2 * g, d = 1 << dsh, r = idx & (d - 1), qb = idx >> dsh, i0 = qb * 256;
    const bf16* Qg = (const bf16*)(F.ws + WS_Q) + g * 256 + hc * 64;
    const bf16* Kg = (const bf16*)(F.ws + WS_K) + g * 256 + hc * 64;
    const bf16* Vg = (const bf16*)(F.ws + WS_V) + g * 256 + hc * 64;
    LAS unsigned char* lds = F.lds;
    {
        const int piece = F.tid & 7;
#pragma unroll
        for (int pass = 0; pass < 6; ++pass) { const int rho = pass * 64 + (F.tid >> 3), i = i0 - 128 + rho;
            u32x4 kv = (u32x4){0u, 0u, 0u, 0u}, vv = kv;
            if (i >= 0) { const size_t tok = (size_t)b * SEQ + (size_t)i * d + r; kv = *(const GAS u32x4*)(Kg + tok * AW + piece * 8); vv = *(const GAS u32x4*)(Vg + tok * AW + piece * 8); }
            *(LAS u32x4*)(lds + ATT_K + rho * ATT_RB + piece * 16) = kv; *(LAS u32x4*)(lds + ATT_V + rho * ATT_RB + piece * 16) = vv; }
    }
    __syncthreads();
    const int w = F.wave, lane = F.lane, ql = lane & 31, h = lane >> 5;
    const size_t tokq = (size_t)b * SEQ + (size_t)(i0 + 32 * w + ql) * d + r;
    bf16x8 qf[4];
#pragma unroll
    for (int s = 0; s < 4; ++s) qf[s] = *(const GAS bf16x8*)(Qg + tokq * AW + 16 * s + 8 * h);
    f32x16 st[5];
#pragma unroll
    for (int j = 0; j < 5; ++j) { st[j] = (f32x16){0.f, 0.f, 0.f, 0.f, 0.f, 0.f, 0.f, 0.f, 0.f, 0.f, 0.f, 0.f, 0.f, 0.f, 0.f, 0.f};
#pragma unroll
        for (int s = 0; s < 4; ++s) { const bf16x8 kf = *(const LAS bf16x8*)(lds + ATT_K + (32 * w + 32 * j + ql) * ATT_RB + (16 * s + 8 * h) * 2);
            st[j] = __builtin_amdgcn_mfma_f32_32x32x16_bf16(kf, qf[s], st[j], 0, 0, 0); } }
    const float sl2 = alibi_slope(g, hc) * (float)d * LOG2E;
    float mx = -3.0e38f;
#pragma unroll
    for (int j = 0; j < 5; ++j)
#pragma unroll
        for (int rg = 0; rg < 16; ++rg) { const int kvl = (rg & 3) + 8 * (rg >> 2) + 4 * h, delta = 128 + ql - 32 * j - kvl, ikv = i0 - 128 + 32 * w + 32 * j + kvl;
            const bool ok = (delta >= 0) && (delta <= 128) && (ikv >= 0);
            const float s2 = ok ? (st[j][rg] * LOG2E - sl2 * (float)delta) : -3.0e38f;
            st[j][rg] = s2; mx = fmaxf(mx, s2); }
    mx = fmaxf(mx, __shfl_xor(mx, 32));
    float den = 0.f;
#pragma unroll
    for (int j = 0; j < 5; ++j)
#pragma unroll
        for (int rg = 0; rg < 16; ++rg) { const float p = fast_exp2(st[j][rg] - mx); st[j][rg] = p; den += p; }
    den += __shfl_xor(den, 32);
    const float inv = 1.0f / den;
    if (h == 0) ((float*)(F.ws + WS_LSE))[((size_t)g * MPR + tokq) * 4 + hc] = (mx + __log2f(den)) * LN2;
    const int qq = (lane & 15) >> 2, pp = lane & 3, gsel = (lane >> 4) & 1;
    f32x16 o[2];
#pragma unroll
    for (int db = 0; db < 2; ++db) { o[db] = (f32x16){0.f, 0.f, 0.f, 0.f, 0.f, 0.f, 0.f, 0.f, 0.f, 0.f, 0.f, 0.f, 0.f, 0.f, 0.f, 0.f}; }
#pragma unroll
    for (int j = 0; j < 5; ++j)
#pragma unroll
        for (int sp = 0; sp < 2; ++sp) {
            u32x4 pw; pw.x = cvt_pk_bf16(st[j][8 * sp + 0] * inv, st[j][8 * sp + 1] * inv); pw.y = cvt_pk_bf16(st[j][8 * sp + 2] * inv, st[j][8 * sp + 3] * inv);
            pw.z = cvt_pk_bf16(st[j][8 * sp + 4] * inv, st[j][8 * sp + 5] * inv); pw.w = cvt_pk_bf16(st[j][8 * sp + 6] * inv, st[j][8 * sp + 7] * inv);
            const bf16x8 pa = __builtin_bit_cast(bf16x8, pw);
#pragma unroll
            for (int db = 0; db < 2; ++db) {
                LAS unsigned char* vp = lds + ATT_V + (32 * w + 32 * j + 16 * sp + 4 * h + qq) * ATT_RB + (32 * db + 16 * gsel + 4 * pp) * 2;
                const s16x4 lo = __builtin_bit_cast(s16x4, __builtin_amdgcn_ds_read_tr16_b64_v4i16((LAS s16x4*)vp));
                const s16x4 hi = __builtin_bit_cast(s16x4, __builtin_amdgcn_ds_read_tr16_b64_v4i16((LAS s16x4*)(vp + 8 * ATT_RB)));
                const bf16x8 vb = (bf16x8){lo[0], lo[1], lo[2], lo[3], hi[0], hi[1], hi[2], hi[3]};
                o[db] = __builtin_amdgcn_mfma_f32_32x32x16_bf16(pa, vb, o[db], 0, 0, 0); } }
    const int odd = lane & 1;
    bf16* OG = (bf16*)(F.ws + WS_OG) + (size_t)g * MPR * SW + hc * 64 + ((lane & 31) - odd) + 32 * odd;
#pragma unroll
    for (int rg = 0; rg < 16; ++rg) { const int qrow = (rg & 3) + 8 * (rg >> 2) + 4 * h; const size_t tok = (size_t)b * SEQ + (size_t)(i0 + 32 * w + qrow) * d + r;
        const float p0 = __shfl_xor(o[0][rg], 1), p1 = __shfl_xor(o[1][rg], 1);
        *(GAS unsigned*)(OG + tok * SW) = odd ? cvt_pk_bf16(p1, o[1][rg]) : cvt_pk_bf16(o[0][rg], p0); }
    __syncthreads();
}
constexpr size_t WS_SOG = WS_US + 128 * 1024, WS_SLSE = WS_US + 256 * 1024;
__device__ __forceinline__ void attn_sample_task(Frame& F, int task, int scr) {
    const int g = task % 3, sh = task / 3, sb = sh >> 2, hc = sh & 3, lane = F.lane;
    LAS float* ps = (LAS float*)(F.lds + scr);
    const int W = 128 << (2 * g), d = 1 << (2 * g);
    const float* cache = FIN(4 + g) + (size_t)sb * W * 512;
    const float* newkv = F.out + (g == 0 ? O_SKV0 : g == 1 ? O_SKV1 : O_SKV2) + ((size_t)(sb * W + W - 1) * 2) * 256;
    const bf16* Qs = (const bf16*)(F.ws + WS_Q) + (size_t)(MPR + sb) * AW + g * 256 + hc * 64;
    const float slope = alibi_slope(g, hc);
    float s0, s1, s2;
    {   u32x4 qw[8]; f32x4 k0[16], k1[16];
        const float* kr0 = (lane == 0) ? newkv + hc * 64 : cache + (size_t)(W - lane * d) * 512 + hc * 64;
        const float* kr1 = cache + (size_t)(W - (lane + 64) * d) * 512 + hc * 64;
#pragma unroll
        for (int c = 0; c < 8; ++c) qw[c] = *(const GAS u32x4*)(Qs + 8 * c);
#pragma unroll
        for (int c = 0; c < 16; ++c) { k0[c] = *(const GAS f32x4*)(kr0 + 4 * c); k1[c] = *(const GAS f32x4*)(kr1 + 4 * c); }
        float d0 = 0.f, d1 = 0.f;
#pragma unroll
        for (int c = 0; c < 16; ++c) { const unsigned w0 = qw[c >> 1][(c & 1) * 2], w1 = qw[c >> 1][(c & 1) * 2 + 1];
            const float q0 = bflo(w0), q1 = bfhi(w0), q2 = bflo(w1), q3 = bfhi(w1);
            d0 += (k0[c][0] * q0 + k0[c][1] * q1) + (k0[c][2] * q2 + k0[c][3] * q3);
            d1 += (k1[c][0] * q0 + k1[c][1] * q1) + (k1[c][2] * q2 + k1[c][3] * q3); }
        s0 = d0 - slope * (float)(lane * d); s1 = d1 - slope * (float)((lane + 64) * d);
        const float* kr2 = cache + hc * 64;
        const int kg = lane >> 4, dc = lane & 15;
        f32x4 va[16];
#pragma unroll
        for (int c = 0; c < 16; ++c) k0[c] = *(const GAS f32x4*)(kr2 + 4 * c);
#pragma unroll
        for (int k = 0; k < 16; ++k) { const int j = 4 * k + kg; const float* vr = (j == 0) ? newkv + 256 + hc * 64 : cache + (size_t)(W - j * d) * 512 + 256 + hc * 64; va[k] = *(const GAS f32x4*)(vr + 4 * dc); }
        float d2 = 0.f;
#pragma unroll
        for (int c = 0; c < 16; ++c) { const unsigned w0 = qw[c >> 1][(c & 1) * 2], w1 = qw[c >> 1][(c & 1) * 2 + 1];
            d2 += (k0[c][0] * bflo(w0) + k0[c][1] * bfhi(w0)) + (k0[c][2] * bflo(w1) + k0[c][3] * bfhi(w1)); }
        s2 = (lane == 0) ? d2 - slope * (float)(128 * d) : -3.0e38f;
        const float m = wave_max(fmaxf(fmaxf(s0, s1), s2));
        const float p0 = __expf(s0 - m), p1 = __expf(s1 - m), p2 = __expf(s2 - m);
        const float den = wave_sum(p0 + p1 + p2);
        ps[lane] = p0; ps[64 + lane] = p1; ps[128 + lane] = p2;
        LDS_WAIT(); asm volatile("" ::: "memory");
        f32x4 vb[17];
#pragma unroll
        for (int k = 0; k < 17; ++k) { const int j = 4 * (16 + k) + kg; const int jj = j <= 128 ? j : 128; vb[k] = *(const GAS f32x4*)(cache + (size_t)(W - jj * d) * 512 + 256 + hc * 64 + 4 * dc); }
        f32x4 o = (f32x4){0.f, 0.f, 0.f, 0.f};
#pragma unroll
        for (int k = 0; k < 16; ++k) o += ps[4 * k + kg] * va[k];
#pragma unroll
        for (int k = 0; k < 17; ++k) { const int j = 4 * (16 + k) + kg; o += (j <= 128 ? ps[j] : 0.f) * vb[k]; }
#pragma unroll
        for (int c = 0; c < 4; ++c) { o[c] += __shfl_xor(o[c], 16); o[c] += __shfl_xor(o[c], 32); }
        LDS_WAIT(); asm volatile("" ::: "memory");
        if (lane < 16) *(GAS f32x4*)((float*)(F.ws + WS_SOG) + (size_t)(sh * 3 + g) * 64 + 4 * dc) = o * (1.0f / den);
        if (lane == 0) ((float*)(F.ws + WS_SLSE))[sh * 3 + g] = m + __logf(den);
    }
}
__device__ __forceinline__ void sample_mix(Frame& F) {
    const int gt = F.bid * (NWAVES * 64) + F.tid;
    if (gt < NSMP * 4 * 64) { const int sh = gt >> 6, dim = gt & 63, sb = sh >> 2, hc = sh & 3;
        const float lv = ((const float*)(F.ws + WS_SLSE))[sh * 3 + (F.lane % 3)];
        const float l0 = __shfl(lv, 0), l1 = __shfl(lv, 1), l2 = __shfl(lv, 2);
        const float mx = fmaxf(fmaxf(l0, l1), l2); const float w0 = __expf(l0 - mx), w1 = __expf(l1 - mx), w2 = __expf(l2 - mx);
        const float* og = (const float*)(F.ws + WS_SOG) + (size_t)sh * 3 * 64 + dim;
        const float ob = (w0 * og[0] + w1 * og[64] + w2 * og[128]) / (w0 + w1 + w2);
        ((bf16*)(F.ws + WS_OB))[(size_t)(MPR + sb) * SW + hc * 64 + dim] = (bf16)f2bf(ob); }
}

__device__ __forceinline__ void p5_combine(Frame& F) {
    const size_t gt = (size_t)F.bid * (NWAVES * 64) + F.tid, NT = (size_t)F.G * NWAVES * 64;
    const float* LSE = (const float*)(F.ws + WS_LSE); const GAS u32x2* OG = (const GAS u32x2*)(F.ws + WS_OG); bf16* OB = (bf16*)(F.ws + WS_OB);
    for (size_t e = gt; e < (size_t)MPR * 64; e += NT) { const size_t tok = e >> 6; const int hc = (int)(e >> 4) & 3;
        const float l0 = LSE[tok * 4 + hc], l1 = LSE[((size_t)MPR + tok) * 4 + hc], l2 = LSE[((size_t)2 * MPR + tok) * 4 + hc];
        const float mx = fmaxf(fmaxf(l0, l1), l2); const float w0 = __expf(l0 - mx), w1 = __expf(l1 - mx), w2 = __expf(l2 - mx); const float inv = 1.0f / (w0 + w1 + w2);
        const u32x2 aw = OG[e], bw = OG[(size_t)MPR * 64 + e], cw = OG[(size_t)2 * MPR * 64 + e];
        const f32x4 a = (f32x4){bflo(aw.x), bfhi(aw.x), bflo(aw.y), bfhi(aw.y)}, b = (f32x4){bflo(bw.x), bfhi(bw.x), bflo(bw.y), bfhi(bw.y)}, c = (f32x4){bflo(cw.x), bfhi(cw.x), bflo(cw.y), bfhi(cw.y)};
        const f32x4 o = (w0 * a + w1 * b + w2 * c) * inv;
        u32x2 pk; pk.x = cvt_pk_bf16(o[0], o[1]); pk.y = cvt_pk_bf16(o[2], o[3]);
        *(GAS u32x2*)(OB + e * 4) = pk; }
}
__device__ __forceinline__ void p5_carry(Frame& F, int g, int b) {
    const int p = F.lane;
    const float* sp = (const float*)(F.ws + WS_SSMP);
    const float ar = sp[SSMP_A32 / 4 + (g * 64 + p) * 2], ai = sp[SSMP_A32 / 4 + (g * 64 + p) * 2 + 1];
    const float* SST = (const float*)(F.ws + WS_SST) + ((size_t)g * 512 + b * 128) * 128; bf16* HS = (bf16*)(F.ws + WS_HS) + ((size_t)g * 512 + b * 128) * 128;
    float hr = 0.f, hi = 0.f;
    for (int cb = 0; cb < NCH; cb += 16) { float sr[16], si[16];
#pragma unroll
        for (int k = 0; k < 16; ++k) { sr[k] = SST[(size_t)(cb + k) * 128 + p]; si[k] = SST[(size_t)(cb + k) * 128 + 64 + p]; }
#pragma unroll
        for (int k = 0; k < 16; ++k) { HS[(size_t)(cb + k) * 128 + p] = (bf16)f2bf(hr); HS[(size_t)(cb + k) * 128 + 64 + p] = (bf16)f2bf(hi);
            const float nr = ar * hr - ai * hi + sr[k], ni = ar * hi + ai * hr + si[k]; hr = nr; hi = ni; } }
    F.out[O_PSR + (size_t)(b * 64 + g) * 64 + p] = hr; F.out[O_PSI + (size_t)(b * 64 + g) * 64 + p] = hi;
}
__device__ __forceinline__ void p5_carry_lds(Frame& F, int g, int b, int bl) {
    const int p = F.lane;
    const float* sp = (const float*)(F.ws + WS_SSMP);
    const float ar = sp[SSMP_A32 / 4 + (g * 64 + p) * 2], ai = sp[SSMP_A32 / 4 + (g * 64 + p) * 2 + 1];
    const LAS float* SL = (const LAS float*)F.lds + (size_t)bl * 128 * 128; bf16* HS = (bf16*)(F.ws + WS_HS) + ((size_t)g * 512 + b * 128) * 128;
    float hr = 0.f, hi = 0.f;
    for (int cb = 0; cb < NCH; cb += 16) { float sr[16], si[16];
#pragma unroll
        for (int k = 0; k < 16; ++k) { sr[k] = SL[(cb + k) * 128 + (p ^ (8 * k))]; si[k] = SL[(cb + k) * 128 + ((64 + p) ^ (8 * k))]; }
#pragma unroll
        for (int k = 0; k < 16; ++k) { HS[(size_t)(cb + k) * 128 + p] = (bf16)f2bf(hr); HS[(size_t)(cb + k) * 128 + 64 + p] = (bf16)f2bf(hi);
            const float nr = ar * hr - ai * hi + sr[k], ni = ar * hi + ai * hr + si[k]; hr = nr; hi = ni; } }
    F.out[O_PSR + (size_t)(b * 64 + g) * 64 + p] = hr; F.out[O_PSI + (size_t)(b * 64 + g) * 64 + p] = hi;
}
__device__ __forceinline__ void p5_sample_ssm(Frame& F, int sb, int g) {
    const int p = F.lane;
    const float* sp = (const float*)(F.ws + WS_SSMP);
    const float ar = sp[SSMP_A1 / 4 + (g * 64 + p) * 2], ai = sp[SSMP_A1 / 4 + (g * 64 + p) * 2 + 1];
    const float h0r = FIN(2)[(size_t)(sb * 64 + g) * 64 + p], h0i = FIN(3)[(size_t)(sb * 64 + g) * 64 + p];
    const float uval = ((const float*)(F.ws + WS_US))[(size_t)sb * DM + g * 16 + (p & 15)];
    const float dsk = FIN(19)[g * 16 + (p & 15)];
    f32x4 bbv[8]; float cr[16], ci[16];
#pragma unroll
    for (int c = 0; c < 8; ++c) bbv[c] = *(const GAS f32x4*)(sp + SSMP_BB / 4 + (size_t)(g * 64 + p) * 32 + 4 * c);
#pragma unroll
    for (int co = 0; co < 16; ++co) { cr[co] = FIN(17)[(size_t)(g * 16 + co) * 64 + p]; ci[co] = FIN(18)[(size_t)(g * 16 + co) * 64 + p]; }
    float bur = 0.f, bui = 0.f;
#pragma unroll
    for (int c = 0; c < 16; ++c) { const float uc = __shfl(uval, c); bur += bbv[c >> 1][(c & 1) * 2] * uc; bui += bbv[c >> 1][(c & 1) * 2 + 1] * uc; }
    const float hr = ar * h0r - ai * h0i + bur, hi = ar * h0i + ai * h0r + bui;
    F.out[O_SSR + (size_t)(sb * 64 + g) * 64 + p] = hr; F.out[O_SSI + (size_t)(sb * 64 + g) * 64 + p] = hi;
    float yv = 0.f;
#pragma unroll
    for (int co = 0; co < 16; ++co) { const float t = wave_sum(cr[co] * hr - ci[co] * hi); if (p == co) yv = t; }
    if (p < 16) { const float y = yv + dsk * uval; ((bf16*)(F.ws + WS_YSM))[(size_t)(MPR + sb) * DM + g * 16 + p] = (bf16)f2bf(gelu_tanh(y)); }
}

struct Sched2 { ge::StdSched a, b; int na;
    __device__ __forceinline__ bool seg(int i, ge::Seg& s) const { if (i < na) return a.seg(i, s); if (!b.seg(i - na, s)) return false; s.geo = 1; return true; } };
template <class EA, class EB> struct Epi2 { EA e0; EB e1;
    template <int AI_N = 2, int M_N = 4> __device__ __forceinline__ void run(const AccT& acc, const ge::Seg& u, int wr, int wc, int fr, int fq) const {
        if (u.geo == 0) e0.template run<AI_N, M_N>(acc, u, wr, wc, fr, fq); else e1.template run<AI_N, M_N>(acc, u, wr, wc, fr, fq); } };

constexpr int N_PHASES = 12;
__global__ void __launch_bounds__(NWAVES * 64, 2) fwd_kernel(Args args) {
    extern __shared__ __attribute__((aligned(16))) unsigned char lds_raw[];
    Frame F;
    F.lds = (LAS unsigned char*)lds_raw;
    F.tid = threadIdx.x; F.lane = F.tid & 63; F.wave = __builtin_amdgcn_readfirstlane(F.tid >> 6);
    F.G = gridDim.x; F.bid = blockIdx.x;
    F.a = &args; F.out = args.out; F.ws = args.ws;
    volatile LAS unsigned* MISC = (volatile LAS unsigned*)(F.lds + MISC_OFF);
    for (int u = F.tid; u < (LDS_BYTES - LDSCTL_OFF) / 4; u += NWAVES * 64) ((LAS unsigned*)(F.lds + LDSCTL_OFF))[u] = 0u;
    __syncthreads();
    const int lo = args.ph_lo, hi = args.ph_hi;
    const bool use_bar = (hi - lo) > 1;
    XcdBarrier bar; bar.bar = (unsigned*)(F.ws + WS_CTL) + CW_BAR; bar.x = 0; bar.st = nullptr;
    if (use_bar) bar = xcd_barrier_post((unsigned*)(F.ws + WS_CTL) + CW_BAR, MISC + 8);
#ifdef ONLY_PHASE
#define IN(k) ((k) == ONLY_PHASE)
#else
#define IN(k) (lo <= (k) && (k) < hi)
#endif
#define SEAM(k) do { if (IN(k) && IN((k) + 1)) xcd_barrier(bar); } while (0)
    bf16* XBF = (bf16*)(F.ws + WS_XBF); float* SSP = (float*)(F.ws + WS_SSP); bf16* HID = (bf16*)(F.ws + WS_HID);

    if (IN(0)) { p0_prologue(F); } SEAM(0);
    if (IN(1)) {
        ge::StdSched S; S.init(XBF, DM * 2, F.ws + WS_WGU1, DM * 2, MPR, 2 * FF, DM, F.G, F.bid);
        fill_rstd(F, S, (const float*)(F.ws + WS_SS0), 1);
        EpiGateUp E{(const LAS float*)(F.lds + RSTAB_OFF), HID}, Es{(const LAS float*)(F.lds + RSTAB_S_OFF), HID}; const ge::GeoDesc gd[1] = {{DM * 2, DM * 2, 0}};
        skinny_phase<false>(F, XBF, DM, F.ws + WS_WGU1, DM, 2 * FF, DM, Es);
        ge::gemm_phase<EpiGateUp, ge::StdSched, 1>(F.lds, S, E, gd);
        if (F.G == 256 && F.bid >= 128) bg_copy(F, BGO_P1 + (F.bid - 128) * BGW_T, BGO_P1 + (F.bid - 127) * BGW_T, F.wave, NWAVES);
    } SEAM(1);
    if (IN(2)) {
        ge::StdSched S; S.init(HID, FF * 2, F.ws + WS_WD1, FF * 2, MPR, DM, FF, F.G, F.bid);
        EpiResid<false> E{0.5f, XBF, SSP, nullptr, (float*)(F.ws + WS_SSPS)}; const ge::GeoDesc gd[1] = {{FF * 2, FF * 2, 0}};
        skinny_phase<true>(F, HID, FF, F.ws + WS_WD1, FF, DM, FF, E);
        if (F.G == 256 && F.bid < BG_NF) bg_copy(F, BGO_S2 + F.bid * BGW_S2, BGO_S2 + (F.bid + 1) * BGW_S2, F.wave, NWAVES);
        ge::gemm_phase<EpiResid<false>, ge::StdSched, 1>(F.lds, S, E, gd);
    } SEAM(2);
    if (IN(3)) {
        ge::StdSched S; S.init(XBF, DM * 2, F.ws + WS_WIN, DM * 2, MPR, NIN, DM, F.G, F.bid);
        fill_rstd(F, S, SSP, 16);
        EpiWin E{(const LAS float*)(F.lds + RSTAB_OFF), (bf16*)(F.ws + WS_U), (bf16*)(F.ws + WS_Q), (bf16*)(F.ws + WS_K), (bf16*)(F.ws + WS_V), (bf16*)(F.ws + WS_GA), (bf16*)(F.ws + WS_GB),
                 (float*)(F.ws + WS_US), FIN(22), FIN(23), F.out};
        EpiWin Es = E; Es.rs = (const LAS float*)(F.lds + RSTAB_S_OFF);
        const ge::GeoDesc gd[1] = {{DM * 2, DM * 2, 0}};
        skinny_phase<false>(F, XBF, DM, F.ws + WS_WIN, DM, NIN, DM, Es);
        ge::gemm_phase<EpiWin, ge::StdSched, 1>(F.lds, S, E, gd);
        if (F.G == 256 && F.bid >= 64) bg_copy(F, BGO_P3 + (F.bid - 64) * BGW_T, BGO_P3 + (F.bid - 63) * BGW_T, F.wave, NWAVES);
    } SEAM(3);
    const bool px = (F.G == 256) && IN(4) && IN(5) && IN(6);
    if (px) {
        if (F.bid < 128) {
            const int g = F.bid >> 1, pm = F.bid & 1;
            { StateSched S{(const char*)(F.ws + WS_U), (const char*)(F.ws + WS_W1T), F.G, F.bid}; EpiStateLds E{};
              const ge::GeoDesc gd[1] = {{1024, 1024, 0, 1}};
              ge::gemm_phase<EpiStateLds, StateSched, 1, true>(F.lds, S, E, gd); }
            __syncthreads();
            if (F.wave < 2) p5_carry_lds(F, g, 2 * pm + F.wave, F.wave);
            else if (F.wave < 5) attn_sample_task(F, F.bid * 3 + (F.wave - 2), RSTAB_OFF + (F.wave - 2) * 1024);
            else bg_copy(F, BGO_XS + F.bid * BGW_XS, BGO_XS + (F.bid + 1) * BGW_XS, F.wave - 5, 3);
            VM_WAIT(); __syncthreads();
            { SsmYSchedB S{(const char*)(F.ws + WS_HS), (const char*)(F.ws + WS_BH), (const char*)(F.ws + WS_U), (const char*)(F.ws + WS_KT), F.bid};
              EpiSsmY E{(bf16*)(F.ws + WS_YSM)};
              const ge::GeoDesc gd[2] = {{256, 256, 0}, {1024, 0, 1}};
              ge::gemm_phase<EpiSsmY, SsmYSchedB, 2>(F.lds, S, E, gd); }
        } else {
            for (int it = F.bid - 128; it < 768; it += 128) attn_item(F, it);
            for (int t = (F.bid - 128) * NWAVES + F.wave; t < NSMP * NG; t += 128 * NWAVES) p5_sample_ssm(F, t >> 6, t & 63);
            bg_copy(F, BGO_XA + (F.bid - 128) * BGW_XA, BGO_XA + (F.bid - 127) * BGW_XA, F.wave, NWAVES);
        }
    } else {
    if (IN(4)) {
        { StateSched S{(const char*)(F.ws + WS_U), (const char*)(F.ws + WS_W1T), F.G, F.bid}; EpiState E{(float*)(F.ws + WS_SST)};
          const ge::GeoDesc gd[1] = {{1024, 1024, 0}};
          ge::gemm_phase<EpiState, StateSched, 1>(F.lds, S, E, gd); }
        __syncthreads();
        for (int it = F.bid; it < 768; it += F.G) attn_item(F, it);
    } SEAM(4);
    if (IN(5)) {
        for (int t = F.bid * NWAVES + F.wave; t < NSMP * NG; t += F.G * NWAVES) p5_sample_ssm(F, t >> 6, t & 63);
        if (F.wave == 0) for (int u = F.bid; u < 256; u += F.G) p5_carry(F, u >> 2, u & 3);
        if (F.wave == 1 || F.wave == 2) for (int t = (F.wave - 1) * F.G + F.bid; t < NSMP * 4 * 3; t += 2 * F.G) attn_sample_task(F, t, F.wave * 2048);
        if (F.G == 256 && F.wave >= 3) { if (F.bid < 128) bg_copy(F, BGO_XS + F.bid * BGW_XS, BGO_XS + (F.bid + 1) * BGW_XS, F.wave - 3, NWAVES - 3);
                                         else bg_copy(F, BGO_XA + (F.bid - 128) * BGW_XA, BGO_XA + (F.bid - 127) * BGW_XA, F.wave - 3, NWAVES - 3); }
    } SEAM(5);
    if (IN(6)) {
        SsmYSched S{(const char*)(F.ws + WS_HS), (const char*)(F.ws + WS_BH), (const char*)(F.ws + WS_U), (const char*)(F.ws + WS_KT), F.G, F.bid};
        EpiSsmY E{(bf16*)(F.ws + WS_YSM)};
        const ge::GeoDesc gd[2] = {{256, 256, 0}, {1024, 0, 1}};
        ge::gemm_phase<EpiSsmY, SsmYSched, 2>(F.lds, S, E, gd);
    }
    }
    SEAM(6);
    if (IN(7)) {
        p5_combine(F); sample_mix(F);
        ge::StdSched S; S.init(F.ws + WS_YSM, DM * 2, F.ws + WS_WGLU, DM * 2, MPR, DM, DM, F.G, F.bid);
        EpiElem<0> E{(const bf16*)(F.ws + WS_YSM), nullptr, (bf16*)(F.ws + WS_YA)}; const ge::GeoDesc gd[1] = {{DM * 2, DM * 2, 0}};
        skinny_phase<true>(F, F.ws + WS_YSM, DM, F.ws + WS_WGLU, DM, DM, DM, E);
        if (F.G == 256 && F.bid < BG_NF) bg_copy(F, BGO_S7 + F.bid * BGW_S7, BGO_S7 + (F.bid + 1) * BGW_S7, F.wave, NWAVES);
        ge::gemm_phase<EpiElem<0>, ge::StdSched, 1>(F.lds, S, E, gd);
    } SEAM(7);
    if (IN(8)) {
        ge::StdSched S0; S0.init(F.ws + WS_OB, SW * 2, F.ws + WS_WPB, SW * 2, MPR, DM, SW, F.G, F.bid);
        ge::StdSched S1; S1.init(F.ws + WS_YA, DM * 2, F.ws + WS_WPA, DM * 2, MPR, DM, DM, F.G, F.bid);
        EpiElem<1> E0{(const bf16*)(F.ws + WS_GB), nullptr, (bf16*)(F.ws + WS_TB)};
        EpiElem<2> E1{(const bf16*)(F.ws + WS_GA), (const bf16*)(F.ws + WS_TB), (bf16*)(F.ws + WS_YSM)};
        skinny_phase<true>(F, F.ws + WS_OB, SW, F.ws + WS_WPB, SW, DM, SW, E0);
        skinny_phase<true>(F, F.ws + WS_YA, DM, F.ws + WS_WPA, DM, DM, DM, E1);
        if (F.G == 256 && F.bid < BG_NF) bg_copy(F, BGO_S8 + F.bid * BGW_S8, BGO_S8 + (F.bid + 1) * BGW_S8, F.wave, NWAVES);
        int na = 0; { ge::Seg t; while (S0.seg(na, t)) ++na; }
        Sched2 S{S0, S1, na}; Epi2<EpiElem<1>, EpiElem<2> > E{E0, E1};
        const ge::GeoDesc gd[2] = {{SW * 2, SW * 2, 0}, {DM * 2, DM * 2, 0}};
        ge::gemm_phase<Epi2<EpiElem<1>, EpiElem<2> >, Sched2, 2>(F.lds, S, E, gd);
    } SEAM(8);
    if (IN(9)) {
        ge::StdSched S; S.init(F.ws + WS_YSM, DM * 2, F.ws + WS_WOUT, DM * 2, MPR, DM, DM, F.G, F.bid);
        EpiResid<false> E{1.0f, XBF, SSP, nullptr, (float*)(F.ws + WS_SSPS)}; const ge::GeoDesc gd[1] = {{DM * 2, DM * 2, 0}};
        skinny_phase<true>(F, F.ws + WS_YSM, DM, F.ws + WS_WOUT, DM, DM, DM, E);
        if (F.G == 256 && F.bid < BG_NF) bg_copy(F, BGO_S9 + F.bid * BGW_S9, BGO_S9 + (F.bid + 1) * BGW_S9, F.wave, NWAVES);
        ge::gemm_phase<EpiResid<false>, ge::StdSched, 1>(F.lds, S, E, gd);
    } SEAM(9);
    if (IN(10)) {
        ge::StdSched S; S.init(XBF, DM * 2, F.ws + WS_WGU2, DM * 2, MPR, 2 * FF, DM, F.G, F.bid);
        fill_rstd(F, S, SSP, 16);
        EpiGateUp E{(const LAS float*)(F.lds + RSTAB_OFF), HID}, Es{(const LAS float*)(F.lds + RSTAB_S_OFF), HID}; const ge::GeoDesc gd[1] = {{DM * 2, DM * 2, 0}};
        skinny_phase<false>(F, XBF, DM, F.ws + WS_WGU2, DM, 2 * FF, DM, Es);
        ge::gemm_phase<EpiGateUp, ge::StdSched, 1>(F.lds, S, E, gd);
        if (F.G == 256 && F.bid >= 128) bg_copy(F, BGO_P10 + (F.bid - 128) * BGW_T, BGO_P10 + (F.bid - 127) * BGW_T, F.wave, NWAVES);
    } SEAM(10);
    if (IN(11)) {
        ge::StdSched S; S.init(HID, FF * 2, F.ws + WS_WD2, FF * 2, MPR, DM, FF, F.G, F.bid);
        EpiResid<true> E{0.5f, XBF, nullptr, F.out, nullptr}; const ge::GeoDesc gd[1] = {{FF * 2, FF * 2, 0}};
        skinny_phase<true>(F, HID, FF, F.ws + WS_WD2, FF, DM, FF, E);
        if (F.G == 256 && F.bid < BG_NF) bg_copy(F, BGO_S11 + F.bid * BGW_S11, BGO_S11 + (F.bid + 1) * BGW_S11, F.wave, NWAVES);
        ge::gemm_phase<EpiResid<true>, ge::StdSched, 1>(F.lds, S, E, gd);
    }
#undef IN
#undef SEAM
}

#ifndef DBG_LAST_PHASE
#define DBG_LAST_PHASE 11
#endif
#ifndef MK_N_LAUNCHES
#define MK_N_LAUNCHES 1
#endif
extern "C" void kernel_launch(void* const* d_in, const int* in_sizes, int n_in, void* d_out, int out_size, void* d_ws, size_t ws_size, hipStream_t stream) {
    static int grid = 0;
    if (grid == 0) {
        if (n_in != 31 || (size_t)out_size != O_END || ws_size < WS_END) { fprintf(stderr, "kernel_launch: unexpected sizes: n_in %d out %d (want %zu) ws %zu (want >= %zu)\n", n_in, out_size, (size_t)O_END, ws_size, (size_t)WS_END); grid = -1; return; }
        int dev = 0, cus = 0, per_cu = 0;
        if (hipGetDevice(&dev) != hipSuccess || hipDeviceGetAttribute(&cus, hipDeviceAttributeMultiprocessorCount, dev) != hipSuccess) { grid = -1; return; }
        if (hipFuncSetAttribute((const void*)fwd_kernel, hipFuncAttributeMaxDynamicSharedMemorySize, LDS_BYTES) != hipSuccess) { fprintf(stderr, "kernel_launch: hipFuncSetAttribute failed\n"); grid = -1; return; }
        if (hipOccupancyMaxActiveBlocksPerMultiprocessor(&per_cu, (const void*)fwd_kernel, NWAVES * 64, LDS_BYTES) != hipSuccess || per_cu < 1) { fprintf(stderr, "kernel_launch: occupancy query says %d\n", per_cu); per_cu = 1; }
        (void)hipGetLastError();
        grid = cus;
    }
    if (grid < 0) return;
    (void)hipMemsetAsync((char*)d_ws + WS_CTL, 0, CTL_ZERO_BYTES, stream);
    Args a{};
    for (int i = 0; i < 31; ++i) a.in[i] = (const float*)d_in[i];
    a.out = (float*)d_out; a.ws = (unsigned char*)d_ws;
    if (MK_N_LAUNCHES == 1) { a.ph_lo = 0; a.ph_hi = N_PHASES; hipLaunchKernelGGL(fwd_kernel, dim3(grid), dim3(NWAVES * 64), LDS_BYTES, stream, a); }
    else for (int p = 0; p < DBG_LAST_PHASE + 1; ++p) { a.ph_lo = p; a.ph_hi = p + 1; hipLaunchKernelGGL(fwd_kernel, dim3(grid), dim3(NWAVES * 64), LDS_BYTES, stream, a); }
}
```

Baseline: 981.7 us.

## Rebalance background work, relayout Q/K/V per head, pipeline attention, fuse sample projections

Bundles many changes. Q/K/V are stored per head with dilated rows grouped contiguously, so attention loads become dense strided reads. Attention items are now taken from a dynamic counter with prefetch pipelining. The late weight transposes move into phase 1's idle blocks, and the per-phase KV background-copy widths are rebalanced. Sample SSM steps are split into load and compute and interleaved, the two skinny projections plus gate mixing are fused into one merged unit, and skinny K-loops are unrolled. It also adds buffer and nontemporal stores, moves acquire fences in the barrier, and shrinks the control zeroing. Together these aim to cut idle time and memory traffic, at the cost of correctness risk from the barrier fence move and the layout change.

```diff
diff --git a/kernel.hip b/kernel.hip
--- a/kernel.hip
+++ b/kernel.hip
@@ -25,7 +25,7 @@
                  O_SKV1 = O_SKV0 + (size_t)32 * 128 * 512, O_SKV2 = O_SKV1 + (size_t)32 * 512 * 512, O_END = O_SKV2 + (size_t)32 * 2048 * 512;
 
 constexpr size_t MiB = 1u << 20;
-constexpr size_t WS_CTL = 0, CTL_ZERO_BYTES = 1 * MiB;
+constexpr size_t WS_CTL = 0, CTL_ZERO_BYTES = 128 * 1024;
 constexpr size_t WS_WGU1 = 1 * MiB;
 constexpr size_t WS_WD1  = 12 * MiB;
 constexpr size_t WS_WIN  = 18 * MiB;
@@ -66,6 +66,7 @@
 static_assert(WS_KT + 64 * KT_STRIDE <= WS_BH && WS_W1T + 64 * 128 * 1024 + 256 * 1024 <= WS_SSMP, "ws map 5");
 
 constexpr int CW_BAR = 4096;
+constexpr int CW_DYN = 24576;
 
 constexpr int RING_BYTES = 131072;
 constexpr int LDSCTL_OFF = RING_BYTES, MISC_OFF = LDSCTL_OFF + 320;
@@ -136,14 +137,14 @@
             asm volatile("s_waitcnt vmcnt(0)" ::: "memory");
             const unsigned og = xb_add(&bar[XB_TOP], 1u);
             const unsigned tg = og / nx;
+            __builtin_amdgcn_fence(__ATOMIC_ACQUIRE, "agent");
             if (og + 1u == (tg + 1u) * nx) xb_add(&bar[XB_TOPGEN], 1u);
             else XB_SPIN(xb_ld(&bar[XB_TOPGEN]) == tg, bar);
-            __builtin_amdgcn_fence(__ATOMIC_ACQUIRE, "agent");
             xb_add(&bar[XB_XGEN(b.x)], 1u);
             asm volatile("s_waitcnt vmcnt(0)" ::: "memory");
         } else {
+            __builtin_amdgcn_fence(__ATOMIC_ACQUIRE, "agent");
             XB_SPIN(xb_ld(&bar[XB_XGEN(b.x)]) == gen, bar);
-            __builtin_amdgcn_fence(__ATOMIC_ACQUIRE, "agent");
             asm volatile("s_waitcnt vmcnt(0)" ::: "memory");
         }
     }
@@ -309,10 +310,10 @@
 }
 
 constexpr int KVR0 = 32 * 127, KVR1 = KVR0 + 32 * 511, KVNR = KVR1 + 32 * 2047;
-constexpr int BGW_P0 = 9, BGW_T = 24, BGW_XS = 4, BGW_XA = 5;
-constexpr int BGW_S2 = 6, BGW_S7 = 4, BGW_S8 = 5, BGW_S9 = 4, BGW_S11 = 6, BG_NF = 224;
-constexpr int BGO_P0 = 0, BGO_P1 = BGO_P0 + 256 * BGW_P0, BGO_P3 = BGO_P1 + 128 * BGW_T, BGO_XS = BGO_P3 + 192 * BGW_T, BGO_XA = BGO_XS + 128 * BGW_XS,
-              BGO_P10 = BGO_XA + 128 * BGW_XA, BGO_S2 = BGO_P10 + 128 * BGW_T, BGO_S7 = BGO_S2 + BG_NF * BGW_S2, BGO_S8 = BGO_S7 + BG_NF * BGW_S7,
+constexpr int BGW_P0 = 6, BGW_T = 24, BGW_T1 = 8, BGW_T10 = 28, BGW_XS = 0, BGW_XA = 13;
+constexpr int BGW_S2 = 4, BGW_S7 = 3, BGW_S8 = 3, BGW_S9 = 3, BGW_S11 = 4, BG_NF = 224;
+constexpr int BGO_P0 = 0, BGO_P1 = BGO_P0 + 256 * BGW_P0, BGO_P3 = BGO_P1 + 128 * BGW_T1, BGO_XS = BGO_P3 + 192 * BGW_T, BGO_XA = BGO_XS + 128 * BGW_XS,
+              BGO_P10 = BGO_XA + 128 * BGW_XA, BGO_S2 = BGO_P10 + 128 * BGW_T10, BGO_S7 = BGO_S2 + BG_NF * BGW_S2, BGO_S8 = BGO_S7 + BG_NF * BGW_S7,
               BGO_S9 = BGO_S8 + BG_NF * BGW_S8, BGO_S11 = BGO_S9 + BG_NF * BGW_S9, BGW_TOT = BGO_S11 + BG_NF * BGW_S11;
 __device__ __forceinline__ void kv_row_ptrs(Frame& F, int rho, const GAS f32x4*& src, GAS f32x4*& dst) {
     const int g = rho < KVR0 ? 0 : (rho < KVR1 ? 1 : 2);
@@ -438,12 +439,12 @@
         for (int c = 0; c < 16; ++c) { sp[SSMP_BB / 4 + ((size_t)(g * 64 + p) * 16 + c) * 2] = bbr[c]; sp[SSMP_BB / 4 + ((size_t)(g * 64 + p) * 16 + c) * 2 + 1] = bbi[c]; }
     }
 }
-__device__ __forceinline__ void p0_prologue(Frame& F) {
+constexpr int P0I_G = (DM / 64) * (FF / 32), P0I_D = (FF / 64) * (DM / 32), P0I_IN = (DM / 64) * (NIN / 32), P0I_SQ = (DM / 64) * (DM / 32), P0I_PB = (SW / 64) * (DM / 32);
+constexpr int P0_NITEMS = 4 * P0I_G + 2 * P0I_D + P0I_IN + 3 * P0I_SQ + P0I_PB, P0_LATE = 2 * P0I_G + P0I_D;
+__device__ __forceinline__ void p0_weights(Frame& F, int lo, int hi, int gw, int NGW) {
     LAS float* scr = (LAS float*)(F.lds + F.wave * 16384);
-    const int gw = F.bid * NWAVES + F.wave, NGW = F.G * NWAVES;
-    constexpr int I_G = (DM / 64) * (FF / 32), I_D = (FF / 64) * (DM / 32), I_IN = (DM / 64) * (NIN / 32), I_SQ = (DM / 64) * (DM / 32), I_PB = (SW / 64) * (DM / 32);
-    constexpr int NITEMS = 4 * I_G + 2 * I_D + I_IN + 3 * I_SQ + I_PB;
-    for (int it = gw; it < NITEMS; it += NGW) {
+    constexpr int I_G = P0I_G, I_D = P0I_D, I_IN = P0I_IN, I_SQ = P0I_SQ, I_PB = P0I_PB;
+    for (int it = lo + gw; it < hi; it += NGW) {
         int r = it;
 #define TR_ITEM(cnt, W_, K_, N_, WT_, rmap, scale_) if (r < (cnt)) { const int nblk = (N_) / 32, kb = r / nblk, nb = r % nblk; \
             p0_transpose_item(W_, K_, N_, (bf16*)(F.ws + (WT_)), rmap(32 * nb), scr, 64 * kb, 32 * nb, scale_, F.lane); continue; } r -= (cnt);
@@ -460,6 +461,11 @@
         TR_ITEM(I_D, FIN(30), FF, DM, WS_WD2, rmap_ident, nullptr)
 #undef TR_ITEM
     }
+}
+__device__ __forceinline__ void p0_prologue(Frame& F) {
+    LAS float* scr = (LAS float*)(F.lds + F.wave * 16384);
+    const int gw = F.bid * NWAVES + F.wave, NGW = F.G * NWAVES;
+    p0_weights(F, 0, F.G == 256 ? P0_NITEMS - P0_LATE : P0_NITEMS, gw, NGW);
     {
         bf16* XB = (bf16*)(F.ws + WS_XBF); float* SS0 = (float*)(F.ws + WS_SS0);
         for (int m0 = 2 * gw; m0 < MPR + NSMP; m0 += 2 * NGW) {
@@ -514,7 +520,7 @@
     __syncthreads();
 }
 struct EpiGateUp {
-    const LAS float* rs; bf16* HID;
+    const LAS float* rs; bf16* HID; __amdgpu_buffer_rsrc_t hsr;
     template <int AI_N = 2, int M_N = 4> __device__ __forceinline__ void run(const AccT& acc, const ge::Seg& u, int wr, int wc, int fr, int fq) const {
         const int row0 = u.pm * 256 + wr * 64 + fr, col0 = u.pn * 128 + wc * 32 + 8 * fq; const LAS float* rp = rs + u.aux * 256 + wr * 64 + fr;
         float rv[AI_N][M_N];
@@ -531,7 +537,7 @@
                 for (int n = 0; n < 2; ++n)
 #pragma unroll
                     for (int i = 0; i < 4; ++i) { const float g = acc[ai][0][m][n][i] * rstd, up = acc[ai][1][m][n][i] * rstd; h[n][i] = g * sigmoidf_(g) * up; }
-                *(GAS u32x4*)(HID + (size_t)row * FF + col0) = pack8(h[0], h[1]); }
+                __builtin_amdgcn_raw_buffer_store_b128(pack8(h[0], h[1]), hsr, (int)(((size_t)row * FF + col0) * 2), 0, 16); }
     }
 };
 template <bool FINAL> struct EpiResid {
@@ -552,7 +558,7 @@
                 for (int bj = 0; bj < 2; ++bj) if ((u.bjmask >> bj) & 1) { const size_t off = (size_t)row * DM + col0 + bj * 128;
                     f32x4 b0, b1; unpack8(bw[m][bj], b0, b1);
                     const f32x4 o0 = b0 + alpha * acc[ai][bj][m][0], o1 = b1 + alpha * acc[ai][bj][m][1];
-                    if (FINAL) { *(GAS f32x4*)(out + doff + col0 + bj * 128) = o0; *(GAS f32x4*)(out + doff + col0 + bj * 128 + 4) = o1; }
+                    if (FINAL) { __builtin_nontemporal_store(o0, (GAS f32x4*)(out + doff + col0 + bj * 128)); __builtin_nontemporal_store(o1, (GAS f32x4*)(out + doff + col0 + bj * 128 + 4)); }
                     else { *(GAS u32x4*)(xb + off) = pack8(o0, o1);
                         sq += (o0[0] * o0[0] + o0[1] * o0[1]) + (o0[2] * o0[2] + o0[3] * o0[3]) + (o1[0] * o1[0] + o1[1] * o1[1]) + (o1[2] * o1[2] + o1[3] * o1[3]); } }
                 if (!FINAL) { sq += __shfl_xor(sq, 16); sq += __shfl_xor(sq, 32);
@@ -560,6 +566,11 @@
         }
     }
 };
+__device__ __forceinline__ size_t qkv_off(int g, int hc, int row) {
+    const int dsh = 2 * g; int ti = row;
+    if (row < MPR) { const int b = row >> 12, t = row & 4095; ti = b * SEQ + (t & ((1 << dsh) - 1)) * (SEQ >> dsh) + (t >> dsh); }
+    return ((size_t)(g * 4 + hc) * MP + ti) * 64;
+}
 struct EpiWin {
     const LAS float* rs; bf16 *U, *Q, *K, *V, *GA, *GB; float* US; const float *qg, *kg; float* out;
     __device__ __forceinline__ float* kvdst(int grp, int row, int which) const {
@@ -607,13 +618,13 @@
 #pragma unroll
                     for (int bj = 0; bj < 2; ++bj) { const int d0 = 32 * bj + 8 * fq;
                         const f32x4 o0 = v[bj][0] * r * gn[bj][0], o1 = v[bj][1] * r * gn[bj][1];
-                        *(GAS u32x4*)((isq ? Q : K) + (size_t)row * AW + grp * 256 + wc * 64 + d0) = pack8(o0, o1);
+                        *(GAS u32x4*)((isq ? Q : K) + qkv_off(grp, wc, row) + d0) = pack8(o0, o1);
                         if (kd) { *(GAS f32x4*)(kd + wc * 64 + d0) = o0; *(GAS f32x4*)(kd + wc * 64 + d0 + 4) = o1; } }
                 } else if (pn < 13) {
                     const int grp = pn - 10; float* vd = kvdst(grp, row, 1);
 #pragma unroll
                     for (int bj = 0; bj < 2; ++bj) { const int d0 = 32 * bj + 8 * fq;
-                        *(GAS u32x4*)(V + (size_t)row * AW + grp * 256 + wc * 64 + d0) = pack8(v[bj][0], v[bj][1]);
+                        *(GAS u32x4*)(V + qkv_off(grp, wc, row) + d0) = pack8(v[bj][0], v[bj][1]);
                         if (vd) { *(GAS f32x4*)(vd + wc * 64 + d0) = v[bj][0]; *(GAS f32x4*)(vd + wc * 64 + d0 + 4) = v[bj][1]; } }
                 } else {
                     bf16* G = pn < 17 ? GA : GB; const int cb = 256 * (pn < 17 ? pn - 13 : pn - 17);
@@ -704,18 +715,25 @@
             for (int n = 0; n < 2; ++n) acc[b][m][n] = (f32x4){0.f, 0.f, 0.f, 0.f};
     const bf16* Ar = A + (size_t)(MPR + fr) * lda + k00 + 8 * fq;
     const bf16* Br = Bt + (size_t)(pn * 256 + 32 * wc + 8 * (fr >> 2) + (fr & 3)) * ldb + k00 + 8 * fq;
-#pragma unroll 4
-    for (int ks = 0; ks < kw; ks += 32) {
-        bf16x8 a[2];
-#pragma unroll
-        for (int m = 0; m < 2; ++m) a[m] = *(const GAS bf16x8*)(Ar + (size_t)(16 * m) * lda + ks);
-#pragma unroll
-        for (int b = 0; b < 2; ++b) if ((bjmask >> b) & 1) {
-#pragma unroll
-            for (int n = 0; n < 2; ++n) { const bf16x8 bf = *(const GAS bf16x8*)(Br + (size_t)(128 * b + 4 * n) * ldb + ks);
-#pragma unroll
-                for (int m = 0; m < 2; ++m) acc[b][m][n] = __builtin_amdgcn_mfma_f32_16x16x32_bf16(bf, a[m], acc[b][m][n], 0, 0, 0); } }
-    }
+#define SK_STEP(ks_) do { const int ks = (ks_); bf16x8 a[2]; \
+        _Pragma("unroll") for (int m = 0; m < 2; ++m) a[m] = *(const GAS bf16x8*)(Ar + (size_t)(16 * m) * lda + ks); \
+        _Pragma("unroll") for (int b = 0; b < 2; ++b) if ((bjmask >> b) & 1) { \
+            _Pragma("unroll") for (int n = 0; n < 2; ++n) { const bf16x8 bf = *(const GAS bf16x8*)(Br + (size_t)(128 * b + 4 * n) * ldb + ks); \
+                _Pragma("unroll") for (int m = 0; m < 2; ++m) acc[b][m][n] = __builtin_amdgcn_mfma_f32_16x16x32_bf16(bf, a[m], acc[b][m][n], 0, 0, 0); } } } while (0)
+    {
+        int k1 = 0;
+        for (; k1 + 192 <= kw; k1 += 192) {
+#pragma unroll
+            for (int u = 0; u < 6; ++u) SK_STEP(k1 + 32 * u); }
+        for (; k1 + 160 <= kw; k1 += 160) {
+#pragma unroll
+            for (int u = 0; u < 5; ++u) SK_STEP(k1 + 32 * u); }
+        for (; k1 + 128 <= kw; k1 += 128) {
+#pragma unroll
+            for (int u = 0; u < 4; ++u) SK_STEP(k1 + 32 * u); }
+        for (; k1 < kw; k1 += 32) SK_STEP(k1);
+    }
+#undef SK_STEP
     LAS f32x4* T = (LAS f32x4*)lds;
 #define SK_WR(slot) do { _Pragma("unroll") for (int b = 0; b < 2; ++b) _Pragma("unroll") for (int m = 0; m < 2; ++m) _Pragma("unroll") for (int n = 0; n < 2; ++n) T[(slot) * 512 + (((b * 2 + m) * 2 + n) * 64) + lane] = acc[b][m][n]; } while (0)
 #define SK_ADD(slot) do { _Pragma("unroll") for (int b = 0; b < 2; ++b) _Pragma("unroll") for (int m = 0; m < 2; ++m) _Pragma("unroll") for (int n = 0; n < 2; ++n) acc[b][m][n] = acc[b][m][n] + T[(slot) * 512 + (((b * 2 + m) * 2 + n) * 64) + lane]; } while (0)
@@ -738,6 +756,59 @@
                 for (int n = 0; n < 2; ++n) o[0][b][m][n] = acc[b][m][n];
         ge::Seg u; u.A = nullptr; u.B = nullptr; u.nt = 0; u.flags = 1; u.geo = 0; u.pm = MPR / 256; u.pn = pn; u.aux = 0; u.bjmask = bjmask;
         E.template run<1, 2>(o, u, 0, wc, fr, fq);
+    }
+#undef SK_WR
+#undef SK_ADD
+    __syncthreads();
+}
+__device__ __forceinline__ void skinny_merge_unit(LAS unsigned char* lds, const bf16* YA, const bf16* WPA, const bf16* OB, const bf16* WPB, const bf16* GA, const bf16* GB, bf16* OUT, int pn, int wc, int bjs) {
+    const int tid = threadIdx.x, w = __builtin_amdgcn_readfirstlane(tid >> 6), lane = tid & 63, fr = lane & 15, fq = lane >> 4;
+    f32x4 acc[2][2][2];
+#pragma unroll
+    for (int b = 0; b < 2; ++b)
+#pragma unroll
+        for (int m = 0; m < 2; ++m)
+#pragma unroll
+            for (int n = 0; n < 2; ++n) acc[b][m][n] = (f32x4){0.f, 0.f, 0.f, 0.f};
+    const int srow = pn * 256 + 128 * bjs + 32 * wc + 8 * (fr >> 2) + (fr & 3);
+    {   const int k00 = w * (DM / 8);
+        const bf16* Ar = YA + (size_t)(MPR + fr) * DM + k00 + 8 * fq; const bf16* Br = WPA + (size_t)srow * DM + k00 + 8 * fq;
+        const bf16* A2 = OB + (size_t)(MPR + fr) * SW + w * (SW / 8) + 8 * fq; const bf16* B2 = WPB + (size_t)srow * SW + w * (SW / 8) + 8 * fq;
+        bf16x8 a[4][2], bfr[4][2], a2[2], b2[2];
+#pragma unroll
+        for (int ks = 0; ks < 4; ++ks)
+#pragma unroll
+            for (int m = 0; m < 2; ++m) { a[ks][m] = *(const GAS bf16x8*)(Ar + (size_t)(16 * m) * DM + 32 * ks); bfr[ks][m] = *(const GAS bf16x8*)(Br + (size_t)(4 * m) * DM + 32 * ks); }
+#pragma unroll
+        for (int m = 0; m < 2; ++m) { a2[m] = *(const GAS bf16x8*)(A2 + (size_t)(16 * m) * SW); b2[m] = *(const GAS bf16x8*)(B2 + (size_t)(4 * m) * SW); }
+#pragma unroll
+        for (int ks = 0; ks < 4; ++ks)
+#pragma unroll
+            for (int n = 0; n < 2; ++n)
+#pragma unroll
+                for (int m = 0; m < 2; ++m) acc[0][m][n] = __builtin_amdgcn_mfma_f32_16x16x32_bf16(bfr[ks][n], a[ks][m], acc[0][m][n], 0, 0, 0);
+#pragma unroll
+        for (int n = 0; n < 2; ++n)
+#pragma unroll
+            for (int m = 0; m < 2; ++m) acc[1][m][n] = __builtin_amdgcn_mfma_f32_16x16x32_bf16(b2[n], a2[m], acc[1][m][n], 0, 0, 0);
+    }
+    LAS f32x4* T = (LAS f32x4*)lds;
+#define SK_WR(slot) do { _Pragma("unroll") for (int b = 0; b < 2; ++b) _Pragma("unroll") for (int m = 0; m < 2; ++m) _Pragma("unroll") for (int n = 0; n < 2; ++n) T[(slot) * 512 + (((b * 2 + m) * 2 + n) * 64) + lane] = acc[b][m][n]; } while (0)
+#define SK_ADD(slot) do { _Pragma("unroll") for (int b = 0; b < 2; ++b) _Pragma("unroll") for (int m = 0; m < 2; ++m) _Pragma("unroll") for (int n = 0; n < 2; ++n) acc[b][m][n] = acc[b][m][n] + T[(slot) * 512 + (((b * 2 + m) * 2 + n) * 64) + lane]; } while (0)
+    if (w >= 4) SK_WR(w - 4);
+    __syncthreads();
+    if (w < 4) SK_ADD(w);
+    if (w == 2 || w == 3) SK_WR(4 + (w - 2));
+    __syncthreads();
+    if (w < 2) SK_ADD(4 + w);
+    if (w == 1) SK_WR(6);
+    __syncthreads();
+    if (w == 0) {
+        SK_ADD(6);
+#pragma unroll
+        for (int m = 0; m < 2; ++m) { const size_t off = (size_t)(MPR + 16 * m + fr) * DM + pn * 256 + 128 * bjs + 32 * wc + 8 * fq;
+            f32x4 ga0, ga1, gb0, gb1; unpack8(*(const GAS u32x4*)(GA + off), ga0, ga1); unpack8(*(const GAS u32x4*)(GB + off), gb0, gb1);
+            *(GAS u32x4*)(OUT + off) = pack8(ga0 * acc[0][m][0] + gb0 * acc[1][m][0], ga1 * acc[0][m][1] + gb1 * acc[1][m][1]); }
     }
 #undef SK_WR
 #undef SK_ADD
@@ -790,24 +861,25 @@
 __device__ __forceinline__ void attn_item(Frame& F, int it) {
     const int g = it >> 8, rem = it & 255, b = rem >> 6, hc = (rem >> 4) & 3, idx = rem & 15;
     const int dsh = 2 * g, d = 1 << dsh, r = idx & (d - 1), qb = idx >> dsh, i0 = qb * 256;
-    const bf16* Qg = (const bf16*)(F.ws + WS_Q) + g * 256 + hc * 64;
-    const bf16* Kg = (const bf16*)(F.ws + WS_K) + g * 256 + hc * 64;
-    const bf16* Vg = (const bf16*)(F.ws + WS_V) + g * 256 + hc * 64;
+    const size_t hb = ((size_t)(g * 4 + hc) * MP + (size_t)b * SEQ + (size_t)r * (SEQ >> dsh)) * 64;
+    const bf16* Qg = (const bf16*)(F.ws + WS_Q) + hb;
+    const bf16* Kg = (const bf16*)(F.ws + WS_K) + hb;
+    const bf16* Vg = (const bf16*)(F.ws + WS_V) + hb;
     LAS unsigned char* lds = F.lds;
-    {
-        const int piece = F.tid & 7;
-#pragma unroll
-        for (int pass = 0; pass < 6; ++pass) { const int rho = pass * 64 + (F.tid >> 3), i = i0 - 128 + rho;
-            u32x4 kv = (u32x4){0u, 0u, 0u, 0u}, vv = kv;
-            if (i >= 0) { const size_t tok = (size_t)b * SEQ + (size_t)i * d + r; kv = *(const GAS u32x4*)(Kg + tok * AW + piece * 8); vv = *(const GAS u32x4*)(Vg + tok * AW + piece * 8); }
-            *(LAS u32x4*)(lds + ATT_K + rho * ATT_RB + piece * 16) = kv; *(LAS u32x4*)(lds + ATT_V + rho * ATT_RB + piece * 16) = vv; }
-    }
-    __syncthreads();
     const int w = F.wave, lane = F.lane, ql = lane & 31, h = lane >> 5;
     const size_t tokq = (size_t)b * SEQ + (size_t)(i0 + 32 * w + ql) * d + r;
     bf16x8 qf[4];
 #pragma unroll
-    for (int s = 0; s < 4; ++s) qf[s] = *(const GAS bf16x8*)(Qg + tokq * AW + 16 * s + 8 * h);
+    for (int s = 0; s < 4; ++s) qf[s] = *(const GAS bf16x8*)(Qg + (size_t)(i0 + 32 * w + ql) * 64 + 16 * s + 8 * h);
+    {
+        const int piece = F.tid & 7;
+#pragma unroll
+        for (int pass = 0; pass < 6; ++pass) { const int rho = pass * 64 + (F.tid >> 3), i = i0 - 128 + rho;
+            u32x4 kv = (u32x4){0u, 0u, 0u, 0u}, vv = kv;
+            if (i >= 0) { kv = *(const GAS u32x4*)(Kg + (size_t)i * 64 + piece * 8); vv = *(const GAS u32x4*)(Vg + (size_t)i * 64 + piece * 8); }
+            *(LAS u32x4*)(lds + ATT_K + rho * ATT_RB + piece * 16) = kv; *(LAS u32x4*)(lds + ATT_V + rho * ATT_RB + piece * 16) = vv; }
+    }
+    __syncthreads();
     f32x16 st[5];
 #pragma unroll
     for (int j = 0; j < 5; ++j) { st[j] = (f32x16){0.f, 0.f, 0.f, 0.f, 0.f, 0.f, 0.f, 0.f, 0.f, 0.f, 0.f, 0.f, 0.f, 0.f, 0.f, 0.f};
@@ -858,6 +930,104 @@
         *(GAS unsigned*)(OG + tok * SW) = odd ? cvt_pk_bf16(p1, o[1][rg]) : cvt_pk_bf16(o[0][rg], p0); }
     __syncthreads();
 }
+struct AttPre { u32x4 k[6]; bf16x8 q[4]; };
+__device__ __forceinline__ void attn_pre_load(Frame& F, int it, AttPre& P) {
+    const int g = it >> 8, rem = it & 255, b = rem >> 6, hc = (rem >> 4) & 3, idx = rem & 15;
+    const int dsh = 2 * g, d = 1 << dsh, r = idx & (d - 1), qb = idx >> dsh, i0 = qb * 256;
+    const size_t hb = ((size_t)(g * 4 + hc) * MP + (size_t)b * SEQ + (size_t)r * (SEQ >> dsh)) * 64;
+    const bf16* Kg = (const bf16*)(F.ws + WS_K) + hb;
+    const int piece = F.tid & 7;
+    { const bf16* Qg = (const bf16*)(F.ws + WS_Q) + hb; const int ql = F.lane & 31, h = F.lane >> 5;
+#pragma unroll
+      for (int s = 0; s < 4; ++s) P.q[s] = *(const GAS bf16x8*)(Qg + (size_t)(i0 + 32 * F.wave + ql) * 64 + 16 * s + 8 * h); }
+#pragma unroll
+    for (int pass = 0; pass < 6; ++pass) { const int rho = pass * 64 + (F.tid >> 3), i = i0 - 128 + rho;
+        u32x4 kv = (u32x4){0u, 0u, 0u, 0u};
+        if (i >= 0) kv = *(const GAS u32x4*)(Kg + (size_t)i * 64 + piece * 8);
+        P.k[pass] = kv; }
+}
+__device__ __forceinline__ int attn_item_pipe(Frame& F, int it, unsigned* ctr, volatile LAS int* nxw, AttPre& P) {
+    const int g = it >> 8, rem = it & 255, b = rem >> 6, hc = (rem >> 4) & 3, idx = rem & 15;
+    const int dsh = 2 * g, d = 1 << dsh, r = idx & (d - 1), qb = idx >> dsh, i0 = qb * 256;
+    const bf16* Vg = (const bf16*)(F.ws + WS_V) + ((size_t)(g * 4 + hc) * MP + (size_t)b * SEQ + (size_t)r * (SEQ >> dsh)) * 64;
+    LAS unsigned char* lds = F.lds;
+    unsigned nx_ = 0u; if (F.tid == 0) nx_ = xb_add(ctr, 1u);
+    int lane_ = F.lane; asm volatile("" : "+v"(lane_));
+    const int w = F.wave, lane = lane_, ql = lane & 31, h = lane >> 5, piece = F.tid & 7;
+    const size_t tokq = (size_t)b * SEQ + (size_t)(i0 + 32 * w + ql) * d + r;
+    u32x4 vv[6];
+#pragma unroll
+    for (int pass = 0; pass < 6; ++pass) { const int rho = pass * 64 + (F.tid >> 3), i = i0 - 128 + rho;
+        u32x4 x = (u32x4){0u, 0u, 0u, 0u};
+        if (i >= 0) x = *(const GAS u32x4*)(Vg + (size_t)i * 64 + piece * 8);
+        vv[pass] = x; }
+    bf16x8 qf[4];
+#pragma unroll
+    for (int s = 0; s < 4; ++s) qf[s] = P.q[s];
+#pragma unroll
+    for (int pass = 0; pass < 6; ++pass) *(LAS u32x4*)(lds + ATT_K + (pass * 64 + (F.tid >> 3)) * ATT_RB + piece * 16) = P.k[pass];
+    __syncthreads();
+    f32x16 st[5];
+#pragma unroll
+    for (int j = 0; j < 5; ++j) { st[j] = (f32x16){0.f, 0.f, 0.f, 0.f, 0.f, 0.f, 0.f, 0.f, 0.f, 0.f, 0.f, 0.f, 0.f, 0.f, 0.f, 0.f};
+#pragma unroll
+        for (int s = 0; s < 4; ++s) { const bf16x8 kf = *(const LAS bf16x8*)(lds + ATT_K + (32 * w + 32 * j + ql) * ATT_RB + (16 * s + 8 * h) * 2);
+            st[j] = __builtin_amdgcn_mfma_f32_32x32x16_bf16(kf, qf[s], st[j], 0, 0, 0); } }
+    const float sl2 = alibi_slope(g, hc) * (float)d * LOG2E;
+    float mx = -3.0e38f;
+#pragma unroll
+    for (int j = 0; j < 5; ++j)
+#pragma unroll
+        for (int rg = 0; rg < 16; ++rg) { const int kvl = (rg & 3) + 8 * (rg >> 2) + 4 * h, delta = 128 + ql - 32 * j - kvl, ikv = i0 - 128 + 32 * w + 32 * j + kvl;
+            const bool ok = (delta >= 0) && (delta <= 128) && (ikv >= 0);
+            const float s2 = ok ? (st[j][rg] * LOG2E - sl2 * (float)delta) : -3.0e38f;
+            st[j][rg] = s2; mx = fmaxf(mx, s2); }
+    mx = fmaxf(mx, __shfl_xor(mx, 32));
+    float den = 0.f;
+#pragma unroll
+    for (int j = 0; j < 5; ++j)
+#pragma unroll
+        for (int rg = 0; rg < 16; ++rg) { const float p = fast_exp2(st[j][rg] - mx); st[j][rg] = p; den += p; }
+    den += __shfl_xor(den, 32);
+    const float inv = 1.0f / den;
+    if (h == 0) ((float*)(F.ws + WS_LSE))[((size_t)g * MPR + tokq) * 4 + hc] = (mx + __log2f(den)) * LN2;
+    u32x4 pk[5][2];
+#pragma unroll
+    for (int j = 0; j < 5; ++j)
+#pragma unroll
+        for (int sp = 0; sp < 2; ++sp) {
+            pk[j][sp].x = cvt_pk_bf16(st[j][8 * sp + 0] * inv, st[j][8 * sp + 1] * inv); pk[j][sp].y = cvt_pk_bf16(st[j][8 * sp + 2] * inv, st[j][8 * sp + 3] * inv);
+            pk[j][sp].z = cvt_pk_bf16(st[j][8 * sp + 4] * inv, st[j][8 * sp + 5] * inv); pk[j][sp].w = cvt_pk_bf16(st[j][8 * sp + 6] * inv, st[j][8 * sp + 7] * inv); }
+#pragma unroll
+    for (int pass = 0; pass < 6; ++pass) *(LAS u32x4*)(lds + ATT_V + (pass * 64 + (F.tid >> 3)) * ATT_RB + piece * 16) = vv[pass];
+    if (F.tid == 0) *nxw = 16 + (int)nx_;
+    __syncthreads();
+    const int nseq = __builtin_amdgcn_readfirstlane(*nxw); const int next_it = nseq < 96 ? 8 * nseq + (F.bid & 7) : 768 + (nseq - 96);
+    if (next_it < 768) attn_pre_load(F, next_it, P);
+    const int qq = (lane & 15) >> 2, pp = lane & 3, gsel = (lane >> 4) & 1;
+    f32x16 o[2];
+#pragma unroll
+    for (int db = 0; db < 2; ++db) { o[db] = (f32x16){0.f, 0.f, 0.f, 0.f, 0.f, 0.f, 0.f, 0.f, 0.f, 0.f, 0.f, 0.f, 0.f, 0.f, 0.f, 0.f}; }
+#pragma unroll
+    for (int j = 0; j < 5; ++j)
+#pragma unroll
+        for (int sp = 0; sp < 2; ++sp) {
+            const bf16x8 pa = __builtin_bit_cast(bf16x8, pk[j][sp]);
+#pragma unroll
+            for (int db = 0; db < 2; ++db) {
+                LAS unsigned char* vp = lds + ATT_V + (32 * w + 32 * j + 16 * sp + 4 * h + qq) * ATT_RB + (32 * db + 16 * gsel + 4 * pp) * 2;
+                const s16x4 lo = __builtin_bit_cast(s16x4, __builtin_amdgcn_ds_read_tr16_b64_v4i16((LAS s16x4*)vp));
+                const s16x4 hi = __builtin_bit_cast(s16x4, __builtin_amdgcn_ds_read_tr16_b64_v4i16((LAS s16x4*)(vp + 8 * ATT_RB)));
+                const bf16x8 vb = (bf16x8){lo[0], lo[1], lo[2], lo[3], hi[0], hi[1], hi[2], hi[3]};
+                o[db] = __builtin_amdgcn_mfma_f32_32x32x16_bf16(pa, vb, o[db], 0, 0, 0); } }
+    const int odd = lane & 1;
+    bf16* OG = (bf16*)(F.ws + WS_OG) + (size_t)g * MPR * SW + hc * 64 + ((lane & 31) - odd) + 32 * odd;
+#pragma unroll
+    for (int rg = 0; rg < 16; ++rg) { const int qrow = (rg & 3) + 8 * (rg >> 2) + 4 * h; const size_t tok = (size_t)b * SEQ + (size_t)(i0 + 32 * w + qrow) * d + r;
+        const float p0 = __shfl_xor(o[0][rg], 1), p1 = __shfl_xor(o[1][rg], 1);
+        *(GAS unsigned*)(OG + tok * SW) = odd ? cvt_pk_bf16(p1, o[1][rg]) : cvt_pk_bf16(o[0][rg], p0); }
+    return next_it;
+}
 constexpr size_t WS_SOG = WS_US + 128 * 1024, WS_SLSE = WS_US + 256 * 1024;
 __device__ __forceinline__ void attn_sample_task(Frame& F, int task, int scr) {
     const int g = task % 3, sh = task / 3, sb = sh >> 2, hc = sh & 3, lane = F.lane;
@@ -865,7 +1035,7 @@
     const int W = 128 << (2 * g), d = 1 << (2 * g);
     const float* cache = FIN(4 + g) + (size_t)sb * W * 512;
     const float* newkv = F.out + (g == 0 ? O_SKV0 : g == 1 ? O_SKV1 : O_SKV2) + ((size_t)(sb * W + W - 1) * 2) * 256;
-    const bf16* Qs = (const bf16*)(F.ws + WS_Q) + (size_t)(MPR + sb) * AW + g * 256 + hc * 64;
+    const bf16* Qs = (const bf16*)(F.ws + WS_Q) + qkv_off(g, hc, MPR + sb);
     const float slope = alibi_slope(g, hc);
     float s0, s1, s2;
     {   u32x4 qw[8]; f32x4 k0[16], k1[16];
@@ -965,28 +1135,32 @@
             const float nr = ar * hr - ai * hi + sr[k], ni = ar * hi + ai * hr + si[k]; hr = nr; hi = ni; } }
     F.out[O_PSR + (size_t)(b * 64 + g) * 64 + p] = hr; F.out[O_PSI + (size_t)(b * 64 + g) * 64 + p] = hi;
 }
-__device__ __forceinline__ void p5_sample_ssm(Frame& F, int sb, int g) {
+struct SsmLd { float ar, ai, h0r, h0i, uval, dsk; f32x4 bbv[8]; float cr[16], ci[16]; };
+__device__ __forceinline__ void p5_sample_ssm_load(Frame& F, int sb, int g, SsmLd& L) {
     const int p = F.lane;
     const float* sp = (const float*)(F.ws + WS_SSMP);
-    const float ar = sp[SSMP_A1 / 4 + (g * 64 + p) * 2], ai = sp[SSMP_A1 / 4 + (g * 64 + p) * 2 + 1];
-    const float h0r = FIN(2)[(size_t)(sb * 64 + g) * 64 + p], h0i = FIN(3)[(size_t)(sb * 64 + g) * 64 + p];
-    const float uval = ((const float*)(F.ws + WS_US))[(size_t)sb * DM + g * 16 + (p & 15)];
-    const float dsk = FIN(19)[g * 16 + (p & 15)];
-    f32x4 bbv[8]; float cr[16], ci[16];
-#pragma unroll
-    for (int c = 0; c < 8; ++c) bbv[c] = *(const GAS f32x4*)(sp + SSMP_BB / 4 + (size_t)(g * 64 + p) * 32 + 4 * c);
-#pragma unroll
-    for (int co = 0; co < 16; ++co) { cr[co] = FIN(17)[(size_t)(g * 16 + co) * 64 + p]; ci[co] = FIN(18)[(size_t)(g * 16 + co) * 64 + p]; }
+    L.ar = sp[SSMP_A1 / 4 + (g * 64 + p) * 2]; L.ai = sp[SSMP_A1 / 4 + (g * 64 + p) * 2 + 1];
+    L.h0r = FIN(2)[(size_t)(sb * 64 + g) * 64 + p]; L.h0i = FIN(3)[(size_t)(sb * 64 + g) * 64 + p];
+    L.uval = ((const float*)(F.ws + WS_US))[(size_t)sb * DM + g * 16 + (p & 15)];
+    L.dsk = FIN(19)[g * 16 + (p & 15)];
+#pragma unroll
+    for (int c = 0; c < 8; ++c) L.bbv[c] = *(const GAS f32x4*)(sp + SSMP_BB / 4 + (size_t)(g * 64 + p) * 32 + 4 * c);
+#pragma unroll
+    for (int co = 0; co < 16; ++co) { L.cr[co] = FIN(17)[(size_t)(g * 16 + co) * 64 + p]; L.ci[co] = FIN(18)[(size_t)(g * 16 + co) * 64 + p]; }
+}
+__device__ __forceinline__ void p5_sample_ssm_step(Frame& F, int sb, int g, const SsmLd& L) {
+    const int p = F.lane;
     float bur = 0.f, bui = 0.f;
 #pragma unroll
-    for (int c = 0; c < 16; ++c) { const float uc = __shfl(uval, c); bur += bbv[c >> 1][(c & 1) * 2] * uc; bui += bbv[c >> 1][(c & 1) * 2 + 1] * uc; }
-    const float hr = ar * h0r - ai * h0i + bur, hi = ar * h0i + ai * h0r + bui;
+    for (int c = 0; c < 16; ++c) { const float uc = __shfl(L.uval, c); bur += L.bbv[c >> 1][(c & 1) * 2] * uc; bui += L.bbv[c >> 1][(c & 1) * 2 + 1] * uc; }
+    const float hr = L.ar * L.h0r - L.ai * L.h0i + bur, hi = L.ar * L.h0i + L.ai * L.h0r + bui;
     F.out[O_SSR + (size_t)(sb * 64 + g) * 64 + p] = hr; F.out[O_SSI + (size_t)(sb * 64 + g) * 64 + p] = hi;
     float yv = 0.f;
 #pragma unroll
-    for (int co = 0; co < 16; ++co) { const float t = wave_sum(cr[co] * hr - ci[co] * hi); if (p == co) yv = t; }
-    if (p < 16) { const float y = yv + dsk * uval; ((bf16*)(F.ws + WS_YSM))[(size_t)(MPR + sb) * DM + g * 16 + p] = (bf16)f2bf(gelu_tanh(y)); }
-}
+    for (int co = 0; co < 16; ++co) { const float t = wave_sum(L.cr[co] * hr - L.ci[co] * hi); if (p == co) yv = t; }
+    if (p < 16) { const float y = yv + L.dsk * L.uval; ((bf16*)(F.ws + WS_YSM))[(size_t)(MPR + sb) * DM + g * 16 + p] = (bf16)f2bf(gelu_tanh(y)); }
+}
+__device__ __forceinline__ void p5_sample_ssm(Frame& F, int sb, int g) { SsmLd L; p5_sample_ssm_load(F, sb, g, L); p5_sample_ssm_step(F, sb, g, L); }
 
 struct Sched2 { ge::StdSched a, b; int na;
     __device__ __forceinline__ bool seg(int i, ge::Seg& s) const { if (i < na) return a.seg(i, s); if (!b.seg(i - na, s)) return false; s.geo = 1; return true; } };
@@ -1021,10 +1195,12 @@
     if (IN(1)) {
         ge::StdSched S; S.init(XBF, DM * 2, F.ws + WS_WGU1, DM * 2, MPR, 2 * FF, DM, F.G, F.bid);
         fill_rstd(F, S, (const float*)(F.ws + WS_SS0), 1);
-        EpiGateUp E{(const LAS float*)(F.lds + RSTAB_OFF), HID}, Es{(const LAS float*)(F.lds + RSTAB_S_OFF), HID}; const ge::GeoDesc gd[1] = {{DM * 2, DM * 2, 0}};
+        const __amdgpu_buffer_rsrc_t hsr = __builtin_amdgcn_make_buffer_rsrc((void*)HID, (short)0, (int)((size_t)MP * FF * 2), 0x00020000);
+        EpiGateUp E{(const LAS float*)(F.lds + RSTAB_OFF), HID, hsr}, Es{(const LAS float*)(F.lds + RSTAB_S_OFF), HID, hsr}; const ge::GeoDesc gd[1] = {{DM * 2, DM * 2, 0}};
         skinny_phase<false>(F, XBF, DM, F.ws + WS_WGU1, DM, 2 * FF, DM, Es);
         ge::gemm_phase<EpiGateUp, ge::StdSched, 1>(F.lds, S, E, gd);
-        if (F.G == 256 && F.bid >= 128) bg_copy(F, BGO_P1 + (F.bid - 128) * BGW_T, BGO_P1 + (F.bid - 127) * BGW_T, F.wave, NWAVES);
+        if (F.G == 256 && F.bid >= 128) { bg_copy(F, BGO_P1 + (F.bid - 128) * BGW_T1, BGO_P1 + (F.bid - 127) * BGW_T1, F.wave, NWAVES);
+            p0_weights(F, P0_NITEMS - P0_LATE, P0_NITEMS, (F.bid - 128) * NWAVES + F.wave, 128 * NWAVES); }
     } SEAM(1);
     if (IN(2)) {
         ge::StdSched S; S.init(HID, FF * 2, F.ws + WS_WD1, FF * 2, MPR, DM, FF, F.G, F.bid);
@@ -1054,16 +1230,25 @@
             __syncthreads();
             if (F.wave < 2) p5_carry_lds(F, g, 2 * pm + F.wave, F.wave);
             else if (F.wave < 5) attn_sample_task(F, F.bid * 3 + (F.wave - 2), RSTAB_OFF + (F.wave - 2) * 1024);
-            else bg_copy(F, BGO_XS + F.bid * BGW_XS, BGO_XS + (F.bid + 1) * BGW_XS, F.wave - 5, 3);
+            else {
+                for (int q = F.wave - 5; q < 8; q += 6) { const int t0 = F.bid * 8 + q, t1 = t0 + 3; const bool two = q + 3 < 8;
+                    SsmLd L0, L1; p5_sample_ssm_load(F, t0 >> 6, t0 & 63, L0); p5_sample_ssm_load(F, two ? t1 >> 6 : t0 >> 6, two ? t1 & 63 : t0 & 63, L1);
+                    p5_sample_ssm_step(F, t0 >> 6, t0 & 63, L0); if (two) p5_sample_ssm_step(F, t1 >> 6, t1 & 63, L1); } }
             VM_WAIT(); __syncthreads();
             { SsmYSchedB S{(const char*)(F.ws + WS_HS), (const char*)(F.ws + WS_BH), (const char*)(F.ws + WS_U), (const char*)(F.ws + WS_KT), F.bid};
               EpiSsmY E{(bf16*)(F.ws + WS_YSM)};
               const ge::GeoDesc gd[2] = {{256, 256, 0}, {1024, 0, 1}};
               ge::gemm_phase<EpiSsmY, SsmYSchedB, 2>(F.lds, S, E, gd); }
         } else {
-            for (int it = F.bid - 128; it < 768; it += 128) attn_item(F, it);
-            for (int t = (F.bid - 128) * NWAVES + F.wave; t < NSMP * NG; t += 128 * NWAVES) p5_sample_ssm(F, t >> 6, t & 63);
-            bg_copy(F, BGO_XA + (F.bid - 128) * BGW_XA, BGO_XA + (F.bid - 127) * BGW_XA, F.wave, NWAVES);
+            {
+                unsigned* ctr = (unsigned*)(F.ws + WS_CTL) + CW_DYN + 64 * (F.bid & 7); volatile LAS int* NXW = (volatile LAS int*)(F.lds + MISC_OFF) + 20;
+                AttPre P; int cur = F.bid - 128; attn_pre_load(F, cur, P);
+                while (cur < 768) cur = attn_item_pipe(F, cur, ctr, NXW, P);
+                __syncthreads();
+            }
+            { const int t0 = 1024 + (F.bid - 128) * NWAVES + F.wave; SsmLd L0; p5_sample_ssm_load(F, t0 >> 6, t0 & 63, L0);
+              bg_copy(F, BGO_XA + (F.bid - 128) * BGW_XA, BGO_XA + (F.bid - 127) * BGW_XA, F.wave, NWAVES);
+              p5_sample_ssm_step(F, t0 >> 6, t0 & 63, L0); }
         }
     } else {
     if (IN(4)) {
@@ -1101,8 +1286,9 @@
         ge::StdSched S1; S1.init(F.ws + WS_YA, DM * 2, F.ws + WS_WPA, DM * 2, MPR, DM, DM, F.G, F.bid);
         EpiElem<1> E0{(const bf16*)(F.ws + WS_GB), nullptr, (bf16*)(F.ws + WS_TB)};
         EpiElem<2> E1{(const bf16*)(F.ws + WS_GA), (const bf16*)(F.ws + WS_TB), (bf16*)(F.ws + WS_YSM)};
-        skinny_phase<true>(F, F.ws + WS_OB, SW, F.ws + WS_WPB, SW, DM, SW, E0);
-        skinny_phase<true>(F, F.ws + WS_YA, DM, F.ws + WS_WPA, DM, DM, DM, E1);
+        for (int j = F.G - 1 - F.bid; j < DM / 32; j += F.G)
+            skinny_merge_unit(F.lds, (const bf16*)(F.ws + WS_YA), (const bf16*)(F.ws + WS_WPA), (const bf16*)(F.ws + WS_OB), (const bf16*)(F.ws + WS_WPB),
+                              (const bf16*)(F.ws + WS_GA), (const bf16*)(F.ws + WS_GB), (bf16*)(F.ws + WS_YSM), j >> 3, (j >> 1) & 3, j & 1);
         if (F.G == 256 && F.bid < BG_NF) bg_copy(F, BGO_S8 + F.bid * BGW_S8, BGO_S8 + (F.bid + 1) * BGW_S8, F.wave, NWAVES);
         int na = 0; { ge::Seg t; while (S0.seg(na, t)) ++na; }
         Sched2 S{S0, S1, na}; Epi2<EpiElem<1>, EpiElem<2> > E{E0, E1};
@@ -1119,10 +1305,11 @@
     if (IN(10)) {
         ge::StdSched S; S.init(XBF, DM * 2, F.ws + WS_WGU2, DM * 2, MPR, 2 * FF, DM, F.G, F.bid);
         fill_rstd(F, S, SSP, 16);
-        EpiGateUp E{(const LAS float*)(F.lds + RSTAB_OFF), HID}, Es{(const LAS float*)(F.lds + RSTAB_S_OFF), HID}; const ge::GeoDesc gd[1] = {{DM * 2, DM * 2, 0}};
+        const __amdgpu_buffer_rsrc_t hsr = __builtin_amdgcn_make_buffer_rsrc((void*)HID, (short)0, (int)((size_t)MP * FF * 2), 0x00020000);
+        EpiGateUp E{(const LAS float*)(F.lds + RSTAB_OFF), HID, hsr}, Es{(const LAS float*)(F.lds + RSTAB_S_OFF), HID, hsr}; const ge::GeoDesc gd[1] = {{DM * 2, DM * 2, 0}};
         skinny_phase<false>(F, XBF, DM, F.ws + WS_WGU2, DM, 2 * FF, DM, Es);
         ge::gemm_phase<EpiGateUp, ge::StdSched, 1>(F.lds, S, E, gd);
-        if (F.G == 256 && F.bid >= 128) bg_copy(F, BGO_P10 + (F.bid - 128) * BGW_T, BGO_P10 + (F.bid - 127) * BGW_T, F.wave, NWAVES);
+        if (F.G == 256 && F.bid >= 128) bg_copy(F, BGO_P10 + (F.bid - 128) * BGW_T10, BGO_P10 + (F.bid - 127) * BGW_T10, F.wave, NWAVES);
     } SEAM(10);
     if (IN(11)) {
         ge::StdSched S; S.init(HID, FF * 2, F.ws + WS_WD2, FF * 2, MPR, DM, FF, F.G, F.bid);
```

Measured after the change: 958.6 us. 1.02x faster.
